# Kernel optimization log

Hardware: AMD Instinct MI355X
Metric: run time of the kernel (lower is better)

## Reference

```python
"""Two layers of a hybrid chunk-streaming encoder (parallel head groups: forgetting attention + multi-head latent attention, memory cross-attention, squared-ReLU MLP), run for a first-chunk group and a later-chunk group with shared weights.

Layer l (pre-RMSNorm, plain residual adds):
  h = rmsnorm(x)
  z = h @ w_in[l]   columns = [fox q | fox k | fox v | fox forget logits | mla q-latent | mla kv-latent | mla rotary key]
  fox: 8 heads x 64, frame-causal softmax attention with logit[t,s] += sum_{s<j<=t} log f[j]
  mla: 4 heads, q/kv low-rank latents (RMSNorm), nope 128 + decoupled rotary 64, v 128, chunk-causal mask (CHUNK=64)
  x += [fox_out (512) | mla_out (512)] @ w_out[l]
  x += memory cross-attention(rmsnorm(x), 256 memory tokens, 4 heads x 256)
  x += relu(rmsnorm(x) @ w_up[l])**2 @ w_down[l]
y = rmsnorm(x, norm_final)

Inputs: x_prompt (BATCH, SEQ, D_MODEL), x_sample (DEC_BATCH, DEC_SEQ, D_MODEL), mem_prompt (BATCH, 256, D_MODEL),
  cache_fox_k / cache_fox_v (DEPTH, DEC_BATCH, PAST_LEN, 8, 64), cache_fox_logf (DEPTH, DEC_BATCH, PAST_LEN, 8),
  cache_mla_ckv (DEPTH, DEC_BATCH, PAST_LEN, 128), cache_mla_krope (DEPTH, DEC_BATCH, PAST_LEN, 64),
  cache_mem_k / cache_mem_v (DEPTH, DEC_BATCH, 256, 4, 256), then the weights.

Returns (y_prompt, y_sample,
  fox_k_p, fox_v_p (DEPTH, BATCH, SEQ, 8, 64), fox_logf_p (DEPTH, BATCH, SEQ, 8),
  mla_ckv_p (DEPTH, BATCH, SEQ, 128), mla_krope_p (DEPTH, BATCH, SEQ, 64),
  mem_k_p, mem_v_p (DEPTH, BATCH, 256, 4, 256),
  fox_k_s, fox_v_s (DEPTH, DEC_BATCH, DEC_SEQ, 8, 64), fox_logf_s (DEPTH, DEC_BATCH, DEC_SEQ, 8),
  mla_ckv_s (DEPTH, DEC_BATCH, DEC_SEQ, 128), mla_krope_s (DEPTH, DEC_BATCH, DEC_SEQ, 64))
"""
import jax, jax.numpy as jnp
from jax import lax

D_MODEL = 1024
BATCH = 8
SEQ = 4096
DEPTH = 2
DEC_BATCH = 32
DEC_SEQ = 32
PAST_LEN = 2048

CHUNK = 64
Q_BLOCK = 128
MIX_WIDTH = D_MODEL
FOX_HEADS = 8
FOX_HEAD_DIM = MIX_WIDTH // 2 // FOX_HEADS
FOX_WIDTH = FOX_HEADS * FOX_HEAD_DIM
MLA_HEADS = 4
MLA_NOPE_DIM = 128
MLA_ROPE_DIM = 64
MLA_V_DIM = MIX_WIDTH // 2 // MLA_HEADS
MLA_WIDTH = MLA_HEADS * MLA_V_DIM
MLA_Q_RANK = 256
MLA_KV_RANK = 128
ROPE_THETA = 10000.0
N_MEM = 256
X_HEADS = 4
X_HEAD_DIM = D_MODEL // X_HEADS
D_FF = 4 * D_MODEL
EPS = 1e-6
FORGET_BIAS = 2.0
IN_SPLITS = [FOX_WIDTH, 2 * FOX_WIDTH, 3 * FOX_WIDTH, 3 * FOX_WIDTH + FOX_HEADS,
             3 * FOX_WIDTH + FOX_HEADS + MLA_Q_RANK,
             3 * FOX_WIDTH + FOX_HEADS + MLA_Q_RANK + MLA_KV_RANK]
IN_COLS = 3 * FOX_WIDTH + FOX_HEADS + MLA_Q_RANK + MLA_KV_RANK + MLA_ROPE_DIM


def rmsnorm(x, g):
    xf = x.astype(jnp.float32)
    y = xf * lax.rsqrt(jnp.mean(jnp.square(xf), axis=-1, keepdims=True) + EPS)
    return (y * g.astype(jnp.float32)).astype(x.dtype)


def rope(x, pos):
    half = x.shape[-1] // 2
    inv = ROPE_THETA ** (-jnp.arange(half, dtype=jnp.float32) / half)
    ang = pos.astype(jnp.float32)[:, None] * inv[None, :]
    shape = (1, x.shape[1]) + (1,) * (x.ndim - 3) + (half,)
    cos = jnp.cos(ang).reshape(shape)
    sin = jnp.sin(ang).reshape(shape)
    xf = x.astype(jnp.float32)
    x1, x2 = xf[..., :half], xf[..., half:]
    return jnp.concatenate([x1 * cos - x2 * sin, x2 * cos + x1 * sin], axis=-1).astype(x.dtype)


def attend(q, k, v, q_pos, k_pos, mask_kind, f_q=None, f_k=None):
    scale = q.shape[-1] ** -0.5
    s = jnp.einsum("bqhd,bkhd->bhqk", q, k).astype(jnp.float32) * scale
    if f_q is not None:
        s = s + (jnp.swapaxes(f_q, 1, 2)[:, :, :, None] - jnp.swapaxes(f_k, 1, 2)[:, :, None, :])
    if mask_kind == "frame":
        allowed = k_pos[None, :] <= q_pos[:, None]
    else:
        allowed = (k_pos[None, :] // CHUNK) <= (q_pos[:, None] // CHUNK)
    s = jnp.where(allowed[None, None], s, -jnp.inf)
    p = jax.nn.softmax(s, axis=-1)
    return jnp.einsum("bhqk,bkhd->bqhd", p.astype(v.dtype), v)


def sweep_attention(q, k, v, q_pos, k_pos, mask_kind, f_q=None, f_k=None):
    b, sq, h, _ = q.shape
    if sq % Q_BLOCK != 0:
        return attend(q, k, v, q_pos, k_pos, mask_kind, f_q, f_k)
    nb = sq // Q_BLOCK

    def to_blocks(a):
        return jnp.moveaxis(a.reshape((b, nb, Q_BLOCK) + a.shape[2:]), 1, 0)

    qb = to_blocks(q)
    pb = q_pos.reshape(nb, Q_BLOCK)
    if f_q is None:
        out = lax.map(lambda a: attend(a[0], k, v, a[1], k_pos, mask_kind), (qb, pb))
    else:
        out = lax.map(lambda a: attend(a[0], k, v, a[1], k_pos, mask_kind, a[2], f_k),
                      (qb, pb, to_blocks(f_q)))
    return jnp.moveaxis(out, 0, 1).reshape(b, sq, h, v.shape[-1])


def memory_kv(mem, g, w_mk, w_mv):
    b, n, _ = mem.shape
    m = rmsnorm(mem, g)
    return ((m @ w_mk).reshape(b, n, X_HEADS, X_HEAD_DIM),
            (m @ w_mv).reshape(b, n, X_HEADS, X_HEAD_DIM))


def cross_attention(h, mk, mv, w_xq, w_xo):
    b, s, _ = h.shape
    q = (h @ w_xq).reshape(b, s, X_HEADS, X_HEAD_DIM)
    sc = jnp.einsum("bqhd,bkhd->bhqk", q, mk).astype(jnp.float32) * (X_HEAD_DIM ** -0.5)
    p = jax.nn.softmax(sc, axis=-1)
    o = jnp.einsum("bhqk,bkhd->bqhd", p.astype(mv.dtype), mv)
    return o.reshape(b, s, X_HEADS * X_HEAD_DIM) @ w_xo


def setup_inputs(seed: int = 0) -> dict:
    key = jax.random.key(seed)
    ks = jax.random.split(key, 28)
    f32 = jnp.float32

    def nrm(i, shape, scale=1.0):
        return jax.random.normal(ks[i], shape, f32) * scale

    def gain(i, shape):
        return 1.0 + 0.1 * nrm(i, shape)

    return {
        "x_prompt": nrm(0, (BATCH, SEQ, D_MODEL)),
        "x_sample": nrm(1, (DEC_BATCH, DEC_SEQ, D_MODEL)),
        "mem_prompt": nrm(2, (BATCH, N_MEM, D_MODEL)),
        "cache_fox_k": nrm(3, (DEPTH, DEC_BATCH, PAST_LEN, FOX_HEADS, FOX_HEAD_DIM)),
        "cache_fox_v": nrm(4, (DEPTH, DEC_BATCH, PAST_LEN, FOX_HEADS, FOX_HEAD_DIM)),
        "cache_fox_logf": jax.nn.log_sigmoid(FORGET_BIAS + nrm(5, (DEPTH, DEC_BATCH, PAST_LEN, FOX_HEADS))),
        "cache_mla_ckv": nrm(6, (DEPTH, DEC_BATCH, PAST_LEN, MLA_KV_RANK)),
        "cache_mla_krope": nrm(7, (DEPTH, DEC_BATCH, PAST_LEN, MLA_ROPE_DIM)),
        "cache_mem_k": nrm(8, (DEPTH, DEC_BATCH, N_MEM, X_HEADS, X_HEAD_DIM)),
        "cache_mem_v": nrm(9, (DEPTH, DEC_BATCH, N_MEM, X_HEADS, X_HEAD_DIM)),
        "norm_mix": gain(10, (DEPTH, D_MODEL)),
        "w_in": nrm(11, (DEPTH, D_MODEL, IN_COLS), D_MODEL ** -0.5),
        "b_forget": FORGET_BIAS + 0.1 * nrm(12, (DEPTH, FOX_HEADS)),
        "mla_q_norm": gain(13, (DEPTH, MLA_Q_RANK)),
        "w_uq": nrm(14, (DEPTH, MLA_Q_RANK, MLA_HEADS * (MLA_NOPE_DIM + MLA_ROPE_DIM)), MLA_Q_RANK ** -0.5),
        "mla_kv_norm": gain(15, (DEPTH, MLA_KV_RANK)),
        "w_ukv": nrm(16, (DEPTH, MLA_KV_RANK, MLA_HEADS * (MLA_NOPE_DIM + MLA_V_DIM)), MLA_KV_RANK ** -0.5),
        "w_out": nrm(17, (DEPTH, MIX_WIDTH, D_MODEL), MIX_WIDTH ** -0.5),
        "norm_cross": gain(18, (DEPTH, D_MODEL)),
        "norm_mem": gain(19, (DEPTH, D_MODEL)),
        "w_xq": nrm(20, (DEPTH, D_MODEL, X_HEADS * X_HEAD_DIM), D_MODEL ** -0.5),
        "w_mk": nrm(21, (DEPTH, D_MODEL, X_HEADS * X_HEAD_DIM), D_MODEL ** -0.5),
        "w_mv": nrm(22, (DEPTH, D_MODEL, X_HEADS * X_HEAD_DIM), D_MODEL ** -0.5),
        "w_xo": nrm(23, (DEPTH, X_HEADS * X_HEAD_DIM, D_MODEL), (X_HEADS * X_HEAD_DIM) ** -0.5),
        "norm_mlp": gain(24, (DEPTH, D_MODEL)),
        "w_up": nrm(25, (DEPTH, D_MODEL, D_FF), D_MODEL ** -0.5),
        "w_down": nrm(26, (DEPTH, D_FF, D_MODEL), D_FF ** -0.5),
        "norm_final": gain(27, (D_MODEL,)),
    }


def reference(x_prompt, x_sample, mem_prompt, cache_fox_k, cache_fox_v, cache_fox_logf,
              cache_mla_ckv, cache_mla_krope, cache_mem_k, cache_mem_v,
              norm_mix, w_in, b_forget, mla_q_norm, w_uq, mla_kv_norm, w_ukv, w_out,
              norm_cross, norm_mem, w_xq, w_mk, w_mv, w_xo, norm_mlp, w_up, w_down, norm_final):

    def mixers(h, pos, l, past):
        b, s, _ = h.shape
        z = h @ w_in[l]
        q_f, k_f, v_f, g_f, c_q, c_kv, k_r = jnp.split(z, IN_SPLITS, axis=-1)
        q_f = q_f.reshape(b, s, FOX_HEADS, FOX_HEAD_DIM)
        k_f = k_f.reshape(b, s, FOX_HEADS, FOX_HEAD_DIM)
        v_f = v_f.reshape(b, s, FOX_HEADS, FOX_HEAD_DIM)
        logf = jax.nn.log_sigmoid((g_f + b_forget[l]).astype(jnp.float32))
        c_kv = rmsnorm(c_kv, mla_kv_norm[l])
        k_r = rope(k_r, pos)
        rows = (k_f, v_f, logf, c_kv, k_r)
        if past is None:
            kf, vf, lf, ckv, kr, k_pos = k_f, v_f, logf, c_kv, k_r, pos
        else:
            pk, pv, plf, pckv, pkr = past
            kf = jnp.concatenate([pk, k_f], axis=1)
            vf = jnp.concatenate([pv, v_f], axis=1)
            lf = jnp.concatenate([plf.astype(jnp.float32), logf], axis=1)
            ckv = jnp.concatenate([pckv, c_kv], axis=1)
            kr = jnp.concatenate([pkr, k_r], axis=1)
            k_pos = jnp.arange(pk.shape[1] + s)
        cum = jnp.cumsum(lf, axis=1)
        fox = sweep_attention(q_f, kf, vf, pos, k_pos, "frame", cum[:, -s:], cum)
        sk = ckv.shape[1]
        q_m = (rmsnorm(c_q, mla_q_norm[l]) @ w_uq[l]).reshape(b, s, MLA_HEADS, MLA_NOPE_DIM + MLA_ROPE_DIM)
        q_m = jnp.concatenate([q_m[..., :MLA_NOPE_DIM], rope(q_m[..., MLA_NOPE_DIM:], pos)], axis=-1)
        kv = (ckv @ w_ukv[l]).reshape(b, sk, MLA_HEADS, MLA_NOPE_DIM + MLA_V_DIM)
        k_m = jnp.concatenate([kv[..., :MLA_NOPE_DIM],
                               jnp.broadcast_to(kr[:, :, None, :], (b, sk, MLA_HEADS, MLA_ROPE_DIM))], axis=-1)
        mla = sweep_attention(q_m, k_m, kv[..., MLA_NOPE_DIM:], pos, k_pos, "chunk")
        mixed = jnp.concatenate([fox.reshape(b, s, FOX_WIDTH), mla.reshape(b, s, MLA_WIDTH)], axis=-1)
        return mixed @ w_out[l], rows

    def layer(x, pos, l, past, mk, mv):
        mix, rows = mixers(rmsnorm(x, norm_mix[l]), pos, l, past)
        x = x + mix
        x = x + cross_attention(rmsnorm(x, norm_cross[l]), mk, mv, w_xq[l], w_xo[l])
        hm = rmsnorm(x, norm_mlp[l])
        x = x + jnp.square(jax.nn.relu(hm @ w_up[l])) @ w_down[l]
        return x, rows

    pos_p = jnp.arange(x_prompt.shape[1])
    pos_s = cache_fox_k.shape[2] + jnp.arange(x_sample.shape[1])
    xp, xs = x_prompt, x_sample
    rows_p, rows_s, mk_p, mv_p = [], [], [], []
    for l in range(DEPTH):
        mk, mv = memory_kv(mem_prompt, norm_mem[l], w_mk[l], w_mv[l])
        xp, rp = layer(xp, pos_p, l, None, mk, mv)
        past = (cache_fox_k[l], cache_fox_v[l], cache_fox_logf[l], cache_mla_ckv[l], cache_mla_krope[l])
        xs, rs = layer(xs, pos_s, l, past, cache_mem_k[l], cache_mem_v[l])
        rows_p.append(rp)
        rows_s.append(rs)
        mk_p.append(mk)
        mv_p.append(mv)

    def stack(rows, i):
        return jnp.stack([r[i] for r in rows])

    y_prompt = rmsnorm(xp, norm_final)
    y_sample = rmsnorm(xs, norm_final)
    return (y_prompt, y_sample,
            stack(rows_p, 0), stack(rows_p, 1), stack(rows_p, 2), stack(rows_p, 3), stack(rows_p, 4),
            jnp.stack(mk_p), jnp.stack(mv_p),
            stack(rows_s, 0), stack(rows_s, 1), stack(rows_s, 2), stack(rows_s, 3), stack(rows_s, 4))
```

## Files before the change

### kernel.hip

```cpp
#include <hip/hip_runtime.h>
#include <hip/hip_cooperative_groups.h>
#include <stdint.h>
#include <string.h>
#include <stdio.h>
namespace cg = cooperative_groups;

#ifndef COOP
#define COOP 1
#endif

#ifndef FOX_KT
#define FOX_KT 128
#endif
#ifndef FOX_PF
#define FOX_PF true
#endif
#ifndef MLA_PF
#define MLA_PF true
#endif
#ifndef LB_MIN
#define LB_MIN 2
#endif
#ifndef BM_BIG
#define BM_BIG 256
#endif
#define DI __device__ __forceinline__
typedef unsigned short u16;
typedef short s16x8 __attribute__((ext_vector_type(8)));
typedef short s16x4 __attribute__((ext_vector_type(4)));
typedef __bf16 bfx8 __attribute__((ext_vector_type(8)));
typedef __bf16 bfx2 __attribute__((ext_vector_type(2)));
typedef float f32x16 __attribute__((ext_vector_type(16)));
typedef float f32x4 __attribute__((ext_vector_type(4)));
typedef float f32x2 __attribute__((ext_vector_type(2)));
typedef unsigned u32x4 __attribute__((ext_vector_type(4)));
typedef unsigned u32x2 __attribute__((ext_vector_type(2)));

constexpr int DM = 1024, NB = 8, SEQ = 4096, NL = 2, DB = 32, DS = 32, PAST = 2048;
constexpr int TP = NB * SEQ;
constexpr int TS = DB * DS;
constexpr int TT = TP + TS;
constexpr int SKS = PAST + DS;
constexpr int KROWS = TP + DB * SKS;
constexpr int INC = 1992, INP = 2048;
constexpr int NMEM = 256, MB = NB + DB;
constexpr int DFF = 4096;

constexpr size_t O_Y = 0;
constexpr size_t O_FKP = (size_t)TT * DM;
constexpr size_t O_FVP = O_FKP + (size_t)NL * TP * 512;
constexpr size_t O_FLP = O_FVP + (size_t)NL * TP * 512;
constexpr size_t O_CKP = O_FLP + (size_t)NL * TP * 8;
constexpr size_t O_KRP = O_CKP + (size_t)NL * TP * 128;
constexpr size_t O_MKP = O_KRP + (size_t)NL * TP * 64;
constexpr size_t O_MVP = O_MKP + (size_t)NL * NB * NMEM * 1024;
constexpr size_t O_FKS = O_MVP + (size_t)NL * NB * NMEM * 1024;
constexpr size_t O_FVS = O_FKS + (size_t)NL * TS * 512;
constexpr size_t O_FLS = O_FVS + (size_t)NL * TS * 512;
constexpr size_t O_CKS = O_FLS + (size_t)NL * TS * 8;
constexpr size_t O_KRS = O_CKS + (size_t)NL * TS * 128;
constexpr size_t O_END = O_KRS + (size_t)NL * TS * 64;

constexpr size_t al256(size_t x) { return (x + 255) / 256 * 256; }
constexpr size_t WE_IN = 0;
constexpr size_t WE_UQ = WE_IN + (size_t)INP * 1024;
constexpr size_t WE_UKV = WE_UQ + (size_t)768 * 256;
constexpr size_t WE_OUT = WE_UKV + (size_t)1024 * 128;
constexpr size_t WE_XQ = WE_OUT + (size_t)1024 * 1024;
constexpr size_t WE_MKV = WE_XQ + (size_t)1024 * 1024;
constexpr size_t WE_XO = WE_MKV + (size_t)2048 * 1024;
constexpr size_t WE_UP = WE_XO + (size_t)1024 * 1024;
constexpr size_t WE_DN = WE_UP + (size_t)4096 * 1024;
constexpr size_t WE_LAYER = WE_DN + (size_t)1024 * 4096;
constexpr size_t WS_WT = 0;
constexpr size_t WS_ROPE = al256(WS_WT + WE_LAYER * 2 * NL);
constexpr size_t WS_ACTA = al256(WS_ROPE + (size_t)4096 * 32 * 8);
constexpr size_t WS_QF = al256(WS_ACTA + (size_t)TT * 1024 * 2);
constexpr size_t WS_FOXK = al256(WS_QF + (size_t)TT * 512 * 2);
constexpr size_t WS_FOXV = al256(WS_FOXK + (size_t)KROWS * 512 * 2);
constexpr size_t WS_CUM = al256(WS_FOXV + (size_t)KROWS * 512 * 2);
constexpr size_t WS_ZC = al256(WS_CUM + (size_t)KROWS * 8 * 4);
constexpr size_t WS_CQN = al256(WS_ZC + (size_t)TT * 448 * 4);
constexpr size_t WS_CKV = al256(WS_CQN + (size_t)TT * 256 * 2);
constexpr size_t WS_KROPE = al256(WS_CKV + (size_t)KROWS * 128 * 2);
constexpr size_t WS_MEMK = al256(WS_KROPE + (size_t)KROWS * 64 * 2);
constexpr size_t WS_MEMV = al256(WS_MEMK + (size_t)NL * MB * NMEM * 1024 * 2);
constexpr size_t WS_HMEM = al256(WS_MEMV + (size_t)NL * MB * NMEM * 1024 * 2);
constexpr size_t WS_R1 = al256(WS_HMEM + (size_t)NL * NB * NMEM * 1024 * 2);
constexpr size_t R1_KV = 0;
constexpr size_t R1_QM = al256((size_t)KROWS * 1024 * 2);
constexpr size_t R1_U = 0;
constexpr size_t R1_XQ = 0;
constexpr size_t WS_BAR = al256(WS_R1 + (size_t)TT * 4096 * 2);
constexpr size_t WS_END = al256(WS_BAR + 3456 * 4);
static_assert(R1_QM + (size_t)TT * 768 * 2 <= (size_t)TT * 4096 * 2, "R1 overflow");

constexpr int SMEM_BYTES = 65536;

struct Params {
  const float* in[28];
  float* out;
  char* ws;
  int wv;
  int pad;
};

DI int get_bid() { int t = blockIdx.x; asm volatile("" : "+s"(t)); return t; }
DI int get_nblk() { int t = gridDim.x; asm volatile("" : "+s"(t)); return t; }
DI int lane_id() { return (int)__builtin_amdgcn_mbcnt_hi(~0u, __builtin_amdgcn_mbcnt_lo(~0u, 0u)); }
DI int get_tid(int wv) { int t = (wv << 6) | lane_id(); asm volatile("" : "+v"(t)); return t; }
DI unsigned pk2(float a, float b) { f32x2 v = {a, b}; return __builtin_bit_cast(unsigned, __builtin_convertvector(v, bfx2)); }
DI u16 f2bf(float a) { return (u16)(pk2(a, 0.f) & 0xffffu); }
DI f32x16 mfma(s16x8 a, s16x8 b, f32x16 c) {
  return __builtin_amdgcn_mfma_f32_32x32x16_bf16(__builtin_bit_cast(bfx8, a), __builtin_bit_cast(bfx8, b), c, 0, 0, 0);
}
DI int crow(int i, int h) { return (i & 3) + 8 * (i >> 2) + 4 * h; }
DI float wave_sum(float v) {
#pragma unroll
  for (int m = 32; m >= 1; m >>= 1) v += __shfl_xor(v, m);
  return v;
}
DI float xhalf_max(float v) {
  auto rr = __builtin_amdgcn_permlane32_swap(__float_as_uint(v), __float_as_uint(v), false, false);
  return fmaxf(__uint_as_float(rr[0]), __uint_as_float(rr[1]));
}
DI float xhalf_sum(float v) {
  auto rr = __builtin_amdgcn_permlane32_swap(__float_as_uint(v), __float_as_uint(v), false, false);
  return __uint_as_float(rr[0]) + __uint_as_float(rr[1]);
}
DI int tok_krow(int tok) {
  if (tok < TP) return tok;
  const int s = tok - TP;
  return TP + (s >> 5) * SKS + PAST + (s & 31);
}
DI int tok_pos(int tok) { return tok < TP ? (tok & (SEQ - 1)) : PAST + ((tok - TP) & 31); }

enum { EPI_IN = 0, EPI_MEM, EPI_UQ, EPI_KV, EPI_RESID, EPI_XQ, EPI_UP, EPI_RESID0 };

template <int EPI, int MI>
DI void epilogue(const Params& P, int l, f32x16 (&acc)[MI][2], int mw, int nw, int r, int h) {
  float* out = P.out;
  char* ws = P.ws;
  if constexpr (EPI == EPI_IN) {
    u16* qf = (u16*)(ws + WS_QF);
    u16* fk = (u16*)(ws + WS_FOXK);
    u16* fv = (u16*)(ws + WS_FOXV);
    float* zc = (float*)(ws + WS_ZC);
    const float* bfg = P.in[12] + l * 8;
#pragma unroll
    for (int mi = 0; mi < MI; mi++) {
#pragma unroll
      for (int i = 0; i < 16; i++) {
        const int row = mw + mi * 32 + crow(i, h);
        const int kr = tok_krow(row);
        const bool isp = row < TP;
        const size_t orow = isp ? ((size_t)l * TP + row) : ((size_t)l * TS + (row - TP));
#pragma unroll
        for (int ni = 0; ni < 2; ni++) {
          const int col = nw + ni * 32 + r;
          const float v = acc[mi][ni][i];
          if (col < 512) {
            qf[(size_t)row * 512 + col] = f2bf(v);
          } else if (col < 1024) {
            const int c = col - 512;
            out[(isp ? O_FKP : O_FKS) + orow * 512 + c] = v;
            fk[(size_t)kr * 512 + c] = f2bf(v);
          } else if (col < 1536) {
            const int c = col - 1024;
            out[(isp ? O_FVP : O_FVS) + orow * 512 + c] = v;
            fv[(size_t)kr * 512 + c] = f2bf(v);
          } else if (col < 1544) {
            const int c = col - 1536;
            const float g = v + bfg[c];
            const float ls = fminf(g, 0.f) - __logf(1.f + __expf(-fabsf(g)));
            out[(isp ? O_FLP : O_FLS) + orow * 8 + c] = ls;
          } else if (col < INC) {
            zc[(size_t)row * 448 + (col - 1544)] = v;
          }
        }
      }
    }
  } else if constexpr (EPI == EPI_MEM) {
    u16* mk = (u16*)(ws + WS_MEMK);
    u16* mv = (u16*)(ws + WS_MEMV);
#pragma unroll
    for (int mi = 0; mi < MI; mi++) {
#pragma unroll
      for (int i = 0; i < 16; i++) {
        const int row = mw + mi * 32 + crow(i, h);
#pragma unroll
        for (int ni = 0; ni < 2; ni++) {
          const int col = nw + ni * 32 + r;
          const float v = acc[mi][ni][i];
          const int c = col & 1023;
          const size_t oidx = ((size_t)l * (NB * NMEM) + row) * 1024 + c;
          const size_t bidx = ((size_t)l * (MB * NMEM) + row) * 1024 + c;
          if (col < 1024) { out[O_MKP + oidx] = v; mk[bidx] = f2bf(v); }
          else { out[O_MVP + oidx] = v; mv[bidx] = f2bf(v); }
        }
      }
    }
  } else if constexpr (EPI == EPI_UQ) {
    u16* qm = (u16*)(ws + WS_R1 + R1_QM);
    const f32x2* rt = (const f32x2*)(ws + WS_ROPE);
    const bool isrope = (nw % 192) == 128;
#pragma unroll
    for (int mi = 0; mi < MI; mi++) {
#pragma unroll
      for (int i = 0; i < 16; i++) {
        const int row = mw + mi * 32 + crow(i, h);
        float x1 = acc[mi][0][i], x2 = acc[mi][1][i];
        if (isrope) {
          const f32x2 cs = rt[tok_pos(row) * 32 + r];
          const float o1 = x1 * cs[0] - x2 * cs[1];
          const float o2 = x2 * cs[0] + x1 * cs[1];
          x1 = o1; x2 = o2;
        }
        qm[(size_t)row * 768 + nw + r] = f2bf(x1);
        qm[(size_t)row * 768 + nw + 32 + r] = f2bf(x2);
      }
    }
  } else if constexpr (EPI == EPI_KV || EPI == EPI_XQ || EPI == EPI_UP) {
    u16* dst; int ld;
    if constexpr (EPI == EPI_KV) { dst = (u16*)(ws + WS_R1 + R1_KV); ld = 1024; }
    else if constexpr (EPI == EPI_XQ) { dst = (u16*)(ws + WS_R1 + R1_XQ); ld = 1024; }
    else { dst = (u16*)(ws + WS_R1 + R1_U); ld = DFF; }
    const bool odd = r & 1;
    const int colb = nw + (r & ~1);
#pragma unroll
    for (int mi = 0; mi < MI; mi++) {
#pragma unroll
      for (int i = 0; i < 16; i += 2) {
        const int row = mw + mi * 32 + crow(i, h) + (odd ? 1 : 0);
#pragma unroll
        for (int ni = 0; ni < 2; ni++) {
          float v0 = acc[mi][ni][i], v1 = acc[mi][ni][i + 1];
          if constexpr (EPI == EPI_UP) { v0 = fmaxf(v0, 0.f); v0 = v0 * v0; v1 = fmaxf(v1, 0.f); v1 = v1 * v1; }
          const float send = odd ? v0 : v1;
          const float recv = __int_as_float(__builtin_amdgcn_mov_dpp(__float_as_int(send), 0xB1, 0xF, 0xF, true));
          const unsigned w = odd ? pk2(recv, v1) : pk2(v0, recv);
          *(unsigned*)(dst + (size_t)row * ld + colb + ni * 32) = w;
        }
      }
    }
  } else if constexpr (EPI == EPI_RESID || EPI == EPI_RESID0) {
#pragma unroll
    for (int mi = 0; mi < MI; mi++) {
#pragma unroll
      for (int i = 0; i < 16; i++) {
        const int row = mw + mi * 32 + crow(i, h);
#pragma unroll
        for (int ni = 0; ni < 2; ni++) {
          unsafeAtomicAdd(out + (size_t)row * DM + nw + ni * 32 + r, EPI == EPI_RESID0 ? acc[mi][ni][i] * 0.f : acc[mi][ni][i]);
        }
      }
    }
  }
}

enum { MASK_NONE = 0, MASK_FRAME = 1, MASK_CHUNK = 2 };
struct AttnJob {
  const u16* Q; int ldq;
  const u16* K1; int ldk1;
  const u16* K2; int ldk2;
  const u16* V; int ldv;
  u16* O; int ldo;
  const float* cq;
  const float* ck;
  int nq, Sk, qpos0;
  float scale_log2;
  int wv;
};

template <int DQK, int D1, int DVT, int MASK, bool BIAS, bool PREFETCH, int LDQ, int LDK1, int LDK2, int LDV, int LDO, int KT>
DI void attn_block(const AttnJob& J, char* smem) {
  constexpr int KP = DQK * 2 + 16;
  constexpr int VP = DVT * 2;
  constexpr int CV = DVT / 8;
  constexpr int NKK = DQK / 16, NDV = DVT / 32;
  constexpr float LOG2E = 1.4426950408889634f;
  char* Ks = smem;
  char* Vs = smem + KT * KP;
  float* cks = (float*)(smem + KT * KP + KT * VP);
  const int tid = get_tid(J.wv), wave = tid >> 6, lane = tid & 63, r = lane & 31, h = lane >> 5;
  const int wq0 = wave * 32;
  const bool active = wq0 < J.nq;
  const int qi = wq0 + r;
  const int qpos = J.qpos0 + qi;
  const int wqmax = J.qpos0 + wq0 + 31;
  const int qmax = J.qpos0 + J.nq - 1;
  const int ntk = (J.Sk + KT - 1) / KT;
  int nt = ntk;
  if (MASK != MASK_NONE) { const int t2 = qmax / KT + 1; nt = t2 < ntk ? t2 : ntk; }

  s16x8 qf[NKK];
  {
    const u16* qp = J.Q + (size_t)qi * LDQ + h * 8;
#pragma unroll
    for (int kk = 0; kk < NKK; kk++) {
      if (active) qf[kk] = *(const s16x8*)(qp + kk * 16);
      else { s16x8 z = {0, 0, 0, 0, 0, 0, 0, 0}; qf[kk] = z; }
    }
  }
  float cqv = 0.f;
  if (BIAS) { if (active) cqv = J.cq[(size_t)qi * 8] * LOG2E; }

  f32x16 o[NDV];
#pragma unroll
  for (int d = 0; d < NDV; d++)
#pragma unroll
    for (int i = 0; i < 16; i++) o[d][i] = 0.f;
  float m_run = -1e30f, l_run = 0.f;

  constexpr int CK1 = D1 / 8, CK2 = (DQK - D1) / 8;
  constexpr int RP1 = 256 / CK1, NP1 = KT / RP1;
  constexpr int RP2 = CK2 ? 256 / (CK2 ? CK2 : 1) : 64, NP2 = CK2 ? KT / RP2 : 0;
  constexpr int RPV = 256 / CV, NPV = KT / RPV;
  u32x4 rk1[NP1], rk2[NP2 ? NP2 : 1], rv[NPV];
  float rck = 0.f;
  const int tq = (lane & 15) >> 2, tp = lane & 3, tblk = (lane >> 4) & 1;
  const int vswz = (DVT >= 128) ? tq : (tq >> 1);
  const int r1 = tid / CK1, c1 = tid % CK1;
  const int r2 = CK2 ? tid / (CK2 ? CK2 : 1) : 0, c2 = CK2 ? tid % (CK2 ? CK2 : 1) : 0;
  const int r3 = tid / CV, c3 = tid % CV;
  const unsigned k1o = (unsigned)(r1 * LDK1 + c1 * 8) * 2u;
  const unsigned k2o = (unsigned)(r2 * LDK2 + c2 * 8) * 2u;
  const unsigned vo = (unsigned)(r3 * LDV + c3 * 8) * 2u;
  const int k1so = r1 * KP + c1 * 16;
  const int k2so = r2 * KP + D1 * 2 + c2 * 16;
  const int vsw = (DVT >= 128) ? (r3 & 3) : ((r3 >> 1) & 1);
  const int vso = KT * KP + r3 * VP + (((c3 >> 2) ^ vsw) * 64) + (c3 & 3) * 16;
  const int vro = KT * KP + (4 * h + tq) * VP + (16 * tblk + 4 * tp) * 2;
  const int kro = r * KP + h * 16;

  auto load_tile = [&](int j) {
    const int kb = j * KT;
#pragma unroll
    for (int i = 0; i < NP1; i++) {
      u32x4 v = {0u, 0u, 0u, 0u};
      if (kb + r1 + i * RP1 < J.Sk) v = *(const u32x4*)((const char*)(J.K1 + (size_t)(kb + i * RP1) * LDK1) + k1o);
      rk1[i] = v;
    }
#pragma unroll
    for (int i = 0; i < NP2; i++) {
      u32x4 v = {0u, 0u, 0u, 0u};
      if (kb + r2 + i * RP2 < J.Sk) v = *(const u32x4*)((const char*)(J.K2 + (size_t)(kb + i * RP2) * LDK2) + k2o);
      rk2[i] = v;
    }
#pragma unroll
    for (int i = 0; i < NPV; i++) {
      u32x4 v = {0u, 0u, 0u, 0u};
      if (kb + r3 + i * RPV < J.Sk) v = *(const u32x4*)((const char*)(J.V + (size_t)(kb + i * RPV) * LDV) + vo);
      rv[i] = v;
    }
    if (BIAS) {
      if (tid < KT) { const int key = kb + tid; rck = key < J.Sk ? J.ck[(size_t)key * 8] * LOG2E : 0.f; }
    }
  };
  auto store_tile = [&]() {
    int a1 = k1so, a2 = k2so, a3 = vso;
    asm volatile("" : "+v"(a1), "+v"(a2), "+v"(a3));
#pragma unroll
    for (int i = 0; i < NP1; i++) *(u32x4*)(smem + a1 + i * RP1 * KP) = rk1[i];
#pragma unroll
    for (int i = 0; i < NP2; i++) *(u32x4*)(smem + a2 + i * RP2 * KP) = rk2[i];
#pragma unroll
    for (int i = 0; i < NPV; i++) *(u32x4*)(smem + a3 + i * RPV * VP) = rv[i];
    if (BIAS) { if (tid < KT) cks[tid] = rck; }
  };

  if (PREFETCH) load_tile(0);
  for (int j = 0; j < nt; j++) {
    __syncthreads();
    if (!PREFETCH) load_tile(j);
    store_tile();
    __syncthreads();
    if (PREFETCH) { if (j + 1 < nt) load_tile(j + 1); }
    const bool need = active && (MASK == MASK_NONE || j * KT <= wqmax);
    if (need) {
      int kro_l = kro, vro_l = vro;
      asm volatile("" : "+v"(kro_l), "+v"(vro_l));
      const char* krd = smem + kro_l;
      const bool needmask = (MASK == MASK_FRAME && j * KT + KT - 1 > J.qpos0 + wq0) || (j * KT + KT - 1 >= J.Sk);
      const int dq = (MASK == MASK_FRAME ? min(qpos, J.Sk - 1) : J.Sk - 1) - j * KT - 4 * h;
#pragma unroll
      for (int hb = 0; hb < KT / 32; hb++) {
        if (MASK == MASK_FRAME && j * KT + hb * 32 > wqmax) continue;
        f32x16 p;
#pragma unroll
        for (int i = 0; i < 16; i++) p[i] = 0.f;
#pragma unroll
        for (int kk = 0; kk < NKK; kk++) {
          const s16x8 kf = *(const s16x8*)(krd + hb * 32 * KP + kk * 32);
          p = mfma(kf, qf[kk], p);
        }
        if (BIAS) {
#pragma unroll
          for (int g = 0; g < 4; g++) {
            const f32x4 c0 = *(const f32x4*)(cks + hb * 32 + 8 * g + 4 * h);
#pragma unroll
            for (int e = 0; e < 4; e++) p[4 * g + e] = fmaf(p[4 * g + e], J.scale_log2, cqv - c0[e]);
          }
        } else {
#pragma unroll
          for (int i = 0; i < 16; i++) p[i] *= J.scale_log2;
        }
        if (needmask) {
#pragma unroll
          for (int i = 0; i < 16; i++) {
            const int cc = (i & 3) + 8 * (i >> 2) + 32 * hb;
            p[i] = (cc <= dq) ? p[i] : -1e30f;
          }
        }
        float mx = p[0];
#pragma unroll
        for (int i = 1; i < 16; i++) mx = fmaxf(mx, p[i]);
        mx = xhalf_max(mx);
        const float m_new = fmaxf(m_run, mx);
        const float alpha = __builtin_amdgcn_exp2f(m_run - m_new);
        m_run = m_new;
        float ps = 0.f;
#pragma unroll
        for (int i = 0; i < 16; i++) { p[i] = __builtin_amdgcn_exp2f(p[i] - m_new); ps += p[i]; }
        l_run = l_run * alpha + ps;
        if (__any(alpha != 1.f)) {
#pragma unroll
          for (int d = 0; d < NDV; d++)
#pragma unroll
            for (int i = 0; i < 16; i++) o[d][i] *= alpha;
        }
        s16x8 pb[2];
        {
          u32x4 w;
          w[0] = pk2(p[0], p[1]); w[1] = pk2(p[2], p[3]); w[2] = pk2(p[4], p[5]); w[3] = pk2(p[6], p[7]);
          pb[0] = __builtin_bit_cast(s16x8, w);
          w[0] = pk2(p[8], p[9]); w[1] = pk2(p[10], p[11]); w[2] = pk2(p[12], p[13]); w[3] = pk2(p[14], p[15]);
          pb[1] = __builtin_bit_cast(s16x8, w);
        }
#pragma unroll
        for (int d = 0; d < NDV; d++) {
          const char* vb = smem + (vro_l + ((d ^ vswz) * 64)) + hb * 32 * VP;
#pragma unroll
          for (int s = 0; s < 2; s++) {
            const s16x4 lo = __builtin_amdgcn_ds_read_tr16_b64_v4i16(
                (__attribute__((address_space(3))) s16x4*)(uintptr_t)(vb + (16 * s) * VP));
            const s16x4 hi = __builtin_amdgcn_ds_read_tr16_b64_v4i16(
                (__attribute__((address_space(3))) s16x4*)(uintptr_t)(vb + (16 * s + 8) * VP));
            const s16x8 vf = __builtin_shufflevector(lo, hi, 0, 1, 2, 3, 4, 5, 6, 7);
            o[d] = mfma(vf, pb[s], o[d]);
          }
        }
      }
    }
  }
  const float lt = xhalf_sum(l_run);
  if (active && qi < J.nq) {
    const float inv = 1.f / lt;
    u16* op = J.O + (size_t)qi * LDO + 4 * h;
#pragma unroll
    for (int d = 0; d < NDV; d++) {
#pragma unroll
      for (int g = 0; g < 4; g++) {
        u32x2 w;
        w[0] = pk2(o[d][4 * g] * inv, o[d][4 * g + 1] * inv);
        w[1] = pk2(o[d][4 * g + 2] * inv, o[d][4 * g + 3] * inv);
        *(u32x2*)(op + d * 32 + 8 * g) = w;
      }
    }
  }
}

template <int NR, bool F32OUT>
DI void rms_rows(const float* __restrict__ xbase, size_t rstride, int nvalid, const float* __restrict__ g, void* dbase, size_t dstride, int lane) {
  f32x4 v[NR][4];
#pragma unroll
  for (int j = 0; j < NR; j++)
#pragma unroll
    for (int i = 0; i < 4; i++) {
      if (j < nvalid) v[j][i] = *(const f32x4*)(xbase + (size_t)j * rstride + i * 256 + lane * 4);
      else { f32x4 z = {0.f, 0.f, 0.f, 0.f}; v[j][i] = z; }
    }
  f32x4 gg[4];
#pragma unroll
  for (int i = 0; i < 4; i++) gg[i] = *(const f32x4*)(g + i * 256 + lane * 4);
#pragma unroll
  for (int j = 0; j < NR; j++) {
    float ss = 0.f;
#pragma unroll
    for (int i = 0; i < 4; i++) ss += v[j][i][0] * v[j][i][0] + v[j][i][1] * v[j][i][1] + v[j][i][2] * v[j][i][2] + v[j][i][3] * v[j][i][3];
    ss = wave_sum(ss);
    const float rs = rsqrtf(ss * (1.f / 1024.f) + 1e-6f);
    if (j < nvalid) {
#pragma unroll
      for (int i = 0; i < 4; i++) {
        if (F32OUT) {
          f32x4 w;
          w[0] = v[j][i][0] * rs * gg[i][0]; w[1] = v[j][i][1] * rs * gg[i][1]; w[2] = v[j][i][2] * rs * gg[i][2]; w[3] = v[j][i][3] * rs * gg[i][3];
          *(f32x4*)((float*)dbase + (size_t)j * dstride + i * 256 + lane * 4) = w;
        } else {
          u32x2 w;
          w[0] = pk2(v[j][i][0] * rs * gg[i][0], v[j][i][1] * rs * gg[i][1]);
          w[1] = pk2(v[j][i][2] * rs * gg[i][2], v[j][i][3] * rs * gg[i][3]);
          *(u32x2*)((u16*)dbase + (size_t)j * dstride + i * 256 + lane * 4) = w;
        }
      }
    }
  }
}

DI void cvt_job(const float* __restrict__ src, u16* __restrict__ dst, int nseg, size_t seglen, size_t sstride, size_t dstride, int wv) {
  const size_t upseg = seglen / 8;
  const size_t total = upseg * nseg;
  const size_t stride = (size_t)get_nblk() * 256;
  for (size_t u0 = (size_t)get_bid() * 256 + get_tid(wv); u0 < total; u0 += 4 * stride) {
    f32x4 a[4], b[4];
    size_t so[4], dd[4];
#pragma unroll
    for (int q = 0; q < 4; q++) {
      const size_t u = u0 + q * stride;
      const size_t uu = u < total ? u : u0;
      const size_t sg = uu / upseg, off = (uu - sg * upseg) * 8;
      so[q] = sg * sstride + off; dd[q] = sg * dstride + off;
      a[q] = *(const f32x4*)(src + so[q]);
      b[q] = *(const f32x4*)(src + so[q] + 4);
    }
#pragma unroll
    for (int q = 0; q < 4; q++) {
      if (u0 + q * stride < total) {
        u32x4 w;
        w[0] = pk2(a[q][0], a[q][1]); w[1] = pk2(a[q][2], a[q][3]); w[2] = pk2(b[q][0], b[q][1]); w[3] = pk2(b[q][2], b[q][3]);
        *(u32x4*)(dst + dd[q]) = w;
      }
    }
  }
}

DI void transpose_job(const float* __restrict__ src, u16* __restrict__ dst, int K, int N, int Npad, int& rot, char* smem, int wv) {
  float* tile = (float*)smem;
  const int tk = K / 64, tn = Npad / 64, ntiles = tk * tn;
  const int G = get_nblk();
  const int tid = get_tid(wv);
  for (int t = (get_bid() + G - (rot % G)) % G; t < ntiles; t += G) {
    const int k0 = (t % tk) * 64, n0 = (t / tk) * 64;
    float v[16];
#pragma unroll
    for (int i = 0; i < 16; i++) {
      const int k = i * 4 + (tid >> 6), n = tid & 63;
      v[i] = (n0 + n < N) ? src[(size_t)(k0 + k) * N + n0 + n] : 0.f;
    }
    __syncthreads();
#pragma unroll
    for (int i = 0; i < 16; i++) {
      const int k = i * 4 + (tid >> 6), n = tid & 63;
      tile[k * 65 + n] = v[i];
    }
    __syncthreads();
#pragma unroll
    for (int i = 0; i < 8; i++) {
      const int n = i * 8 + (tid >> 5), k = (tid & 31) * 2;
      *(unsigned*)(dst + (size_t)(n0 + n) * K + k0 + k) = pk2(tile[k * 65 + n], tile[(k + 1) * 65 + n]);
    }
  }
  rot += ntiles;
}

DI u16* wt_ptr(const Params& P, int l, size_t eoff) { return (u16*)(P.ws + WS_WT) + (size_t)l * WE_LAYER + eoff; }

DI void phase_prep(const Params& P, char* smem) {
  const int tid = get_tid(P.wv), lane = tid & 63;
  const int gw = get_bid() * 4 + (tid >> 6), nw = get_nblk() * 4;
  int rot = 0;
  for (int l = 0; l < NL; l++) {
    transpose_job(P.in[11] + (size_t)l * 1024 * INC, wt_ptr(P, l, WE_IN), 1024, INC, INP, rot, smem, P.wv);
    transpose_job(P.in[14] + (size_t)l * 256 * 768, wt_ptr(P, l, WE_UQ), 256, 768, 768, rot, smem, P.wv);
    transpose_job(P.in[16] + (size_t)l * 128 * 1024, wt_ptr(P, l, WE_UKV), 128, 1024, 1024, rot, smem, P.wv);
    transpose_job(P.in[17] + (size_t)l * 1024 * 1024, wt_ptr(P, l, WE_OUT), 1024, 1024, 1024, rot, smem, P.wv);
    transpose_job(P.in[20] + (size_t)l * 1024 * 1024, wt_ptr(P, l, WE_XQ), 1024, 1024, 1024, rot, smem, P.wv);
    transpose_job(P.in[21] + (size_t)l * 1024 * 1024, wt_ptr(P, l, WE_MKV), 1024, 1024, 1024, rot, smem, P.wv);
    transpose_job(P.in[22] + (size_t)l * 1024 * 1024, wt_ptr(P, l, WE_MKV) + (size_t)1024 * 1024, 1024, 1024, 1024, rot, smem, P.wv);
    transpose_job(P.in[23] + (size_t)l * 1024 * 1024, wt_ptr(P, l, WE_XO), 1024, 1024, 1024, rot, smem, P.wv);
    transpose_job(P.in[25] + (size_t)l * 1024 * 4096, wt_ptr(P, l, WE_UP), 1024, 4096, 4096, rot, smem, P.wv);
    transpose_job(P.in[26] + (size_t)l * 4096 * 1024, wt_ptr(P, l, WE_DN), 4096, 1024, 1024, rot, smem, P.wv);
  }
  {
    f32x2* rt = (f32x2*)(P.ws + WS_ROPE);
    for (int i = get_bid() * 256 + tid; i < 4096 * 32; i += get_nblk() * 256) {
      const int pos = i >> 5, j = i & 31;
      const float inv = powf(10000.f, -(float)j / 32.f);
      const float ang = (float)pos * inv;
      f32x2 cs; cs[0] = cosf(ang); cs[1] = sinf(ang);
      rt[i] = cs;
    }
  }
  for (int l = 0; l < NL; l++) {
    const size_t seg = (size_t)DB * NMEM * 1024;
    cvt_job(P.in[8] + l * seg, (u16*)(P.ws + WS_MEMK) + ((size_t)l * MB + NB) * NMEM * 1024, 1, seg, 0, 0, P.wv);
    cvt_job(P.in[9] + l * seg, (u16*)(P.ws + WS_MEMV) + ((size_t)l * MB + NB) * NMEM * 1024, 1, seg, 0, 0, P.wv);
  }
  for (int rr = gw; rr < NL * NB * NMEM; rr += nw) {
    const int l = rr / (NB * NMEM), row = rr % (NB * NMEM);
    rms_rows<1, false>(P.in[2] + (size_t)row * 1024, 0, 1, P.in[19] + l * 1024, (u16*)(P.ws + WS_HMEM) + (size_t)rr * 1024, 0, lane);
  }
  {
    const size_t n4 = (size_t)TT * 256;
    const size_t np4 = (size_t)TP * 256;
    const size_t stride = (size_t)get_nblk() * 256;
    for (size_t i0 = (size_t)get_bid() * 256 + tid; i0 < n4; i0 += 4 * stride) {
      f32x4 v[4];
#pragma unroll
      for (int q = 0; q < 4; q++) {
        const size_t i = i0 + q * stride;
        const size_t ii = i < n4 ? i : i0;
        v[q] = (ii < np4) ? *(const f32x4*)(P.in[0] + ii * 4) : *(const f32x4*)(P.in[1] + (ii - np4) * 4);
      }
#pragma unroll
      for (int q = 0; q < 4; q++) {
        const size_t i = i0 + q * stride;
        if (i < n4) *(f32x4*)(P.out + i * 4) = v[q];
      }
    }
  }
}

DI void phase_norm(const Params& P, const float* g, int cache_layer) {
  const int tid = get_tid(P.wv), lane = tid & 63;
  const int gw = get_bid() * 4 + (tid >> 6), nw = get_nblk() * 4;
  u16* h = (u16*)(P.ws + WS_ACTA);
  for (int row = gw; row < TT; row += 4 * nw) {
    const int nv = (TT - row + nw - 1) / nw;
    rms_rows<4, false>(P.out + (size_t)row * 1024, (size_t)nw * 1024, nv < 4 ? nv : 4, g, h + (size_t)row * 1024, (size_t)nw * 1024, lane);
  }
  if (cache_layer >= 0) {
    const int l = cache_layer;
    cvt_job(P.in[3] + (size_t)l * DB * PAST * 512, (u16*)(P.ws + WS_FOXK) + (size_t)TP * 512, DB, (size_t)PAST * 512, (size_t)PAST * 512, (size_t)SKS * 512, P.wv);
    cvt_job(P.in[4] + (size_t)l * DB * PAST * 512, (u16*)(P.ws + WS_FOXV) + (size_t)TP * 512, DB, (size_t)PAST * 512, (size_t)PAST * 512, (size_t)SKS * 512, P.wv);
    cvt_job(P.in[6] + (size_t)l * DB * PAST * 128, (u16*)(P.ws + WS_CKV) + (size_t)TP * 128, DB, (size_t)PAST * 128, (size_t)PAST * 128, (size_t)SKS * 128, P.wv);
    cvt_job(P.in[7] + (size_t)l * DB * PAST * 64, (u16*)(P.ws + WS_KROPE) + (size_t)TP * 64, DB, (size_t)PAST * 64, (size_t)PAST * 64, (size_t)SKS * 64, P.wv);
  }
}

DI void phase_final(const Params& P) {
  const int tid = get_tid(P.wv), lane = tid & 63;
  const int gw = get_bid() * 4 + (tid >> 6), nw = get_nblk() * 4;
  const float* g = P.in[27];
  for (int row = gw; row < TT; row += 4 * nw) {
    const int nv = (TT - row + nw - 1) / nw;
    rms_rows<4, true>(P.out + (size_t)row * 1024, (size_t)nw * 1024, nv < 4 ? nv : 4, g, P.out + (size_t)row * 1024, (size_t)nw * 1024, lane);
  }
}

DI void phase_post(const Params& P, int l, char* smem) {
  const int tid = get_tid(P.wv), lane = tid & 63;
  const int gw = get_bid() * 4 + (tid >> 6), nw = get_nblk() * 4;
  const float* zc = (const float*)(P.ws + WS_ZC);
  u16* cqn = (u16*)(P.ws + WS_CQN);
  u16* ckv = (u16*)(P.ws + WS_CKV);
  u16* krp = (u16*)(P.ws + WS_KROPE);
  const f32x2* rt = (const f32x2*)(P.ws + WS_ROPE);
  const float* gq = P.in[13] + l * 256;
  const float* gkv = P.in[15] + l * 128;
  for (int tok0 = gw; tok0 < TT; tok0 += 4 * nw) {
    f32x4 vq[4]; f32x2 vk[4]; float vr[4];
#pragma unroll
    for (int j = 0; j < 4; j++) {
      const int tk = tok0 + j * nw;
      const float* z = zc + (size_t)(tk < TT ? tk : tok0) * 448;
      vq[j] = *(const f32x4*)(z + lane * 4);
      vk[j] = *(const f32x2*)(z + 256 + lane * 2);
      vr[j] = z[384 + lane];
    }
    const f32x4 ggq = *(const f32x4*)(gq + lane * 4);
    const f32x2 ggk = *(const f32x2*)(gkv + lane * 2);
#pragma unroll
    for (int j = 0; j < 4; j++) {
      const int tok = tok0 + j * nw;
      if (tok >= TT) break;
      const bool isp = tok < TP;
      const size_t orow = isp ? ((size_t)l * TP + tok) : ((size_t)l * TS + (tok - TP));
      const int kr = tok_krow(tok);
      {
        const f32x4 v = vq[j];
        const float ss = wave_sum(v[0] * v[0] + v[1] * v[1] + v[2] * v[2] + v[3] * v[3]);
        const float rs = rsqrtf(ss * (1.f / 256.f) + 1e-6f);
        u32x2 w;
        w[0] = pk2(v[0] * rs * ggq[0], v[1] * rs * ggq[1]);
        w[1] = pk2(v[2] * rs * ggq[2], v[3] * rs * ggq[3]);
        *(u32x2*)(cqn + (size_t)tok * 256 + lane * 4) = w;
      }
      {
        const f32x2 v = vk[j];
        const float ss = wave_sum(v[0] * v[0] + v[1] * v[1]);
        const float rs = rsqrtf(ss * (1.f / 128.f) + 1e-6f);
        f32x2 o; o[0] = v[0] * rs * ggk[0]; o[1] = v[1] * rs * ggk[1];
        *(f32x2*)(P.out + (isp ? O_CKP : O_CKS) + orow * 128 + lane * 2) = o;
        *(unsigned*)(ckv + (size_t)kr * 128 + lane * 2) = pk2(o[0], o[1]);
      }
      {
        const float x = vr[j];
        const float y = __shfl_xor(x, 32);
        const f32x2 cs = rt[tok_pos(tok) * 32 + (lane & 31)];
        const float o = (lane < 32) ? (x * cs[0] - y * cs[1]) : (x * cs[0] + y * cs[1]);
        P.out[(isp ? O_KRP : O_KRS) + orow * 64 + lane] = o;
        krp[(size_t)kr * 64 + lane] = f2bf(o);
      }
    }
  }
  float* cum = (float*)(P.ws + WS_CUM);
  float* wtot = (float*)smem;
  const int wave = tid >> 6;
  for (int it = get_bid(); it < NB + DB; it += get_nblk()) {
    const bool isp = it < NB;
    const int b = isp ? it : it - NB;
    const int ppt = isp ? 16 : 9;
    const int npos = isp ? SEQ : SKS;
    const float* srcA; const float* srcB; int nA;
    size_t krow0;
    if (isp) { srcA = P.out + O_FLP + ((size_t)l * TP + (size_t)b * SEQ) * 8; srcB = srcA; nA = SEQ; krow0 = (size_t)b * SEQ; }
    else {
      srcA = P.in[5] + ((size_t)l * DB + b) * PAST * 8;
      srcB = P.out + O_FLS + ((size_t)l * TS + (size_t)b * DS) * 8 - (size_t)PAST * 8;
      nA = PAST; krow0 = (size_t)TP + (size_t)b * SKS;
    }
    const int p0 = tid * ppt;
    f32x4 va[16], vb[16];
#pragma unroll
    for (int j = 0; j < 16; j++) {
      const int p = p0 + j;
      f32x4 z = {0.f, 0.f, 0.f, 0.f};
      va[j] = z; vb[j] = z;
      if (j < ppt && p < npos) {
        const float* s = (p < nA ? srcA : srcB) + (size_t)p * 8;
        va[j] = *(const f32x4*)s; vb[j] = *(const f32x4*)(s + 4);
      }
    }
#pragma unroll
    for (int j = 1; j < 16; j++) { va[j] += va[j - 1]; vb[j] += vb[j - 1]; }
    f32x4 ta = va[15], tb = vb[15];
#pragma unroll
    for (int d = 1; d < 64; d <<= 1) {
#pragma unroll
      for (int e = 0; e < 4; e++) {
        const float ua = __shfl_up(ta[e], d), ub = __shfl_up(tb[e], d);
        if (lane >= d) { ta[e] += ua; tb[e] += ub; }
      }
    }
    __syncthreads();
    if (lane == 63) { *(f32x4*)(wtot + wave * 8) = ta; *(f32x4*)(wtot + wave * 8 + 4) = tb; }
    __syncthreads();
    f32x4 pa = ta - va[15], pb = tb - vb[15];
    for (int w2 = 0; w2 < wave; w2++) { pa += *(const f32x4*)(wtot + w2 * 8); pb += *(const f32x4*)(wtot + w2 * 8 + 4); }
#pragma unroll
    for (int j = 0; j < 16; j++) {
      const int p = p0 + j;
      if (j < ppt && p < npos) {
        float* d = cum + (krow0 + p) * 8;
        *(f32x4*)d = va[j] + pa; *(f32x4*)(d + 4) = vb[j] + pb;
      }
    }
  }
}

template <int EPI, int BM>
DI void gemm_phase(const Params& P, int l, const u16* __restrict__ A, int lda, const u16* __restrict__ Bt, int ldb, int K, int M, int N,
                   char* smem, int& rot) {
  constexpr int MI = BM / 64;
  constexpr int STAGE = (BM + 128) * 64;
  constexpr int NSLOT = 65536 / STAGE;
  constexpr int DEPTH = NSLOT - 1;
  constexpr int GPS = MI + 2;
  constexpr int SM = (BM == 256) ? 4 : 8, SNN = 64 / SM;
  const int tid = get_tid(P.wv), wave = tid >> 6, lane = tid & 63, r = lane & 31, h = lane >> 5;
  const int wm = wave >> 1, wn = wave & 1;
  const int TM = M / BM, TN = N >> 7;
  const int G = get_nblk();
  const int bid = get_bid();
  const bool sup = (G == 512) && ((TN % SNN) == 0) && ((TM % SM) == 0);
  const int SN = TN / SNN;
  const int nunits = sup ? (TM / SM) * SN : TM * TN;
  const int ustep = sup ? 8 : G;
  const int slot8 = bid >> 3;
  int u = sup ? (int)((bid + 8 - (rot & 7)) & 7) : (int)((bid + G - (rot % G)) % G);
  rot += nunits;
  if (u >= nunits) return;
  const int lrow = tid >> 2, lc = tid & 3;
  const int pc = (lc ^ ((tid >> 4) & 3)) * 8;
  const int nk = K >> 5;
  const int sw = (r >> 2) & 3;
  const int xo0 = ((0 + h) ^ sw) * 16, xo1 = ((2 + h) ^ sw) * 16;
  const int aro = (wm * (BM / 2) + r) * 64, bro = BM * 64 + (wn * 64 + r) * 64;
  auto tile_of = [&](int uu, int& m0, int& n0) {
    if (sup) { const int sm = uu / SN, sn = uu - sm * SN; m0 = (sm * SM + (slot8 / SNN)) * BM; n0 = (sn * SNN + (slot8 % SNN)) << 7; }
    else { const int mt = uu / TN; m0 = mt * BM; n0 = (uu - mt * TN) << 7; }
  };
  auto issue = [&](int m0, int n0, int ks, int slot) {
    const u16* ag = A + (size_t)(m0 + lrow) * lda + pc + ks * 32;
    const u16* bg = Bt + (size_t)(n0 + lrow) * ldb + pc + ks * 32;
    char* dst = smem + slot * STAGE + tid * 16;
#pragma unroll
    for (int i = 0; i < MI; i++)
      __builtin_amdgcn_global_load_lds((const unsigned*)(ag + (size_t)i * 64 * lda), (__attribute__((address_space(3))) unsigned*)(dst + i * 4096), 16, 0, 0);
#pragma unroll
    for (int i = 0; i < 2; i++)
      __builtin_amdgcn_global_load_lds((const unsigned*)(bg + (size_t)i * 64 * ldb), (__attribute__((address_space(3))) unsigned*)(dst + BM * 64 + i * 4096), 16, 0, 0);
  };
  int m0, n0;
  tile_of(u, m0, n0);
  int ui = u, ki = 0, mi0 = m0, ni0 = n0;
  bool idone = false;
  int pend = 0;
  unsigned g = 0;
  asm volatile("s_waitcnt vmcnt(0) lgkmcnt(0)" ::: "memory");
  __builtin_amdgcn_s_barrier();
#pragma unroll 1
  for (int s = 0; s < DEPTH; s++) {
    if (!idone) {
      issue(mi0, ni0, ki, (g + pend) % NSLOT);
      pend++;
      if (++ki == nk) { ki = 0; ui += ustep; if (ui < nunits) tile_of(ui, mi0, ni0); else idone = true; }
    }
  }
  while (true) {
    f32x16 acc[MI][2];
#pragma unroll
    for (int a = 0; a < MI; a++)
#pragma unroll
      for (int b = 0; b < 2; b++)
#pragma unroll
        for (int i = 0; i < 16; i++) acc[a][b][i] = 0.f;
#pragma unroll 1
    for (int kt = 0; kt < nk; kt++) {
      if (DEPTH == 3) {
        if (pend >= 3) asm volatile("s_waitcnt vmcnt(8)" ::: "memory");
        else if (pend == 2) asm volatile("s_waitcnt vmcnt(4)" ::: "memory");
        else asm volatile("s_waitcnt vmcnt(0)" ::: "memory");
      } else {
        asm volatile("s_waitcnt vmcnt(0)" ::: "memory");
      }
      asm volatile("s_waitcnt lgkmcnt(0)" ::: "memory");
      __builtin_amdgcn_s_barrier();
      if (DEPTH == 1) pend = 0;
      if (!idone) {
        issue(mi0, ni0, ki, (g + (DEPTH == 1 ? 1 : pend)) % NSLOT);
        if (DEPTH == 1) pend = 1;
        if (++ki == nk) { ki = 0; ui += ustep; if (ui < nunits) tile_of(ui, mi0, ni0); else idone = true; }
      } else {
        if (DEPTH != 1) pend--;
      }
      const char* sb = smem + (g % NSLOT) * STAGE;
      g++;
      {
        s16x8 a[MI], a2[MI];
#pragma unroll
        for (int i = 0; i < MI; i++) { a[i] = *(const s16x8*)(sb + aro + i * 32 * 64 + xo0); a2[i] = *(const s16x8*)(sb + aro + i * 32 * 64 + xo1); }
        const s16x8 b0 = *(const s16x8*)(sb + bro + xo0);
        const s16x8 b1 = *(const s16x8*)(sb + bro + 32 * 64 + xo0);
        const s16x8 b2 = *(const s16x8*)(sb + bro + xo1);
        const s16x8 b3 = *(const s16x8*)(sb + bro + 32 * 64 + xo1);
#pragma unroll
        for (int i = 0; i < MI; i++) { acc[i][0] = mfma(a[i], b0, acc[i][0]); acc[i][1] = mfma(a[i], b1, acc[i][1]); }
#pragma unroll
        for (int i = 0; i < MI; i++) { acc[i][0] = mfma(a2[i], b2, acc[i][0]); acc[i][1] = mfma(a2[i], b3, acc[i][1]); }
      }
    }
    epilogue<EPI, MI>(P, l, acc, m0 + wm * (BM / 2), n0 + wn * 64, r, h);
    u += ustep;
    if (u >= nunits) break;
    tile_of(u, m0, n0);
  }
  asm volatile("s_waitcnt vmcnt(0) lgkmcnt(0)" ::: "memory");
}

DI void phase_attn(const Params& P, int l, char* smem) {
  const u16* qf = (const u16*)(P.ws + WS_QF);
  const u16* fk = (const u16*)(P.ws + WS_FOXK);
  const u16* fv = (const u16*)(P.ws + WS_FOXV);
  const float* cum = (const float*)(P.ws + WS_CUM);
  const u16* qm = (const u16*)(P.ws + WS_R1 + R1_QM);
  const u16* kv = (const u16*)(P.ws + WS_R1 + R1_KV);
  const u16* krp = (const u16*)(P.ws + WS_KROPE);
  u16* mixed = (u16*)(P.ws + WS_ACTA);
  constexpr float LOG2E = 1.4426950408889634f;
  const int total = 384 + 32 * 96;
  for (int t = get_bid(); t < total; t += get_nblk()) {
    bool isfox, issample; int b, hd, qb = 0;
    if (t < 256) { isfox = true; issample = true; b = t >> 3; hd = t & 7; }
    else if (t < 384) { isfox = false; issample = true; const int u = t - 256; b = u >> 2; hd = u & 3; }
    else {
      const int u = t - 384; const int grp = u / 96; int w = u % 96; qb = 31 - grp; issample = false;
      if (w < 32) { isfox = false; b = w >> 2; hd = w & 3; }
      else { w -= 32; isfox = true; b = w >> 3; hd = w & 7; }
    }
    AttnJob J;
    J.wv = P.wv;
    size_t tok0, krow0;
    if (issample) { tok0 = (size_t)TP + (size_t)b * DS; krow0 = (size_t)TP + (size_t)b * SKS; J.nq = DS; J.Sk = SKS; J.qpos0 = PAST; }
    else { tok0 = (size_t)b * SEQ + (size_t)qb * 128; krow0 = (size_t)b * SEQ; J.nq = 128; J.Sk = SEQ; J.qpos0 = qb * 128; }
    if (isfox) {
      J.Q = qf + tok0 * 512 + hd * 64; J.ldq = 512;
      J.K1 = fk + krow0 * 512 + hd * 64; J.ldk1 = 512; J.K2 = J.K1; J.ldk2 = 512;
      J.V = fv + krow0 * 512 + hd * 64; J.ldv = 512;
      J.O = mixed + tok0 * 1024 + hd * 64; J.ldo = 1024;
      J.cq = cum + (krow0 + (size_t)J.qpos0) * 8 + hd;
      J.ck = cum + krow0 * 8 + hd;
      J.scale_log2 = 0.125f * LOG2E;
      attn_block<64, 64, 64, MASK_FRAME, true, FOX_PF, 512, 512, 512, 512, 1024, FOX_KT>(J, smem);
    } else {
      J.Q = qm + tok0 * 768 + hd * 192; J.ldq = 768;
      J.K1 = kv + krow0 * 1024 + hd * 256; J.ldk1 = 1024;
      J.K2 = krp + krow0 * 64; J.ldk2 = 64;
      J.V = kv + krow0 * 1024 + hd * 256 + 128; J.ldv = 1024;
      J.O = mixed + tok0 * 1024 + 512 + hd * 128; J.ldo = 1024;
      J.cq = nullptr; J.ck = nullptr;
      J.scale_log2 = 0.07216878364870322f * LOG2E;
      attn_block<192, 128, 128, MASK_CHUNK, false, MLA_PF, 768, 1024, 64, 1024, 1024, 64>(J, smem);
    }
  }
}

DI void phase_cross(const Params& P, int l, char* smem) {
  const u16* xq = (const u16*)(P.ws + WS_R1 + R1_XQ);
  const u16* mk = (const u16*)(P.ws + WS_MEMK) + (size_t)l * MB * NMEM * 1024;
  const u16* mv = (const u16*)(P.ws + WS_MEMV) + (size_t)l * MB * NMEM * 1024;
  u16* xo = (u16*)(P.ws + WS_ACTA);
  constexpr float LOG2E = 1.4426950408889634f;
  const int nsamp = DB * 4 * 2;
  const int total = nsamp + 256 * 4 * 2;
  for (int t = get_bid(); t < total; t += get_nblk()) {
    AttnJob J;
    J.wv = P.wv;
    size_t tok0; int mb, hd, half;
    if (t < nsamp) { const int b = t >> 3; hd = (t >> 1) & 3; half = t & 1; tok0 = (size_t)TP + (size_t)b * DS; mb = NB + b; J.nq = DS; }
    else { const int u = t - nsamp; const int qbk = u >> 3; hd = (u >> 1) & 3; half = u & 1; tok0 = (size_t)qbk * 128; mb = qbk >> 5; J.nq = 128; }
    J.Sk = NMEM; J.qpos0 = 0;
    J.Q = xq + tok0 * 1024 + hd * 256; J.ldq = 1024;
    J.K1 = mk + (size_t)mb * NMEM * 1024 + hd * 256; J.ldk1 = 1024; J.K2 = J.K1; J.ldk2 = 1024;
    J.V = mv + (size_t)mb * NMEM * 1024 + hd * 256 + half * 128; J.ldv = 1024;
    J.O = xo + tok0 * 1024 + hd * 256 + half * 128; J.ldo = 1024;
    J.cq = nullptr; J.ck = nullptr;
    J.scale_log2 = 0.0625f * LOG2E;
    attn_block<256, 256, 128, MASK_NONE, false, false, 1024, 1024, 1024, 1024, 1024, 64>(J, smem);
  }
}

#define XB_TMO      128
#define XB_XCNT(j)  (256  + 64 * (j))
#define XB_XSUB(j)  (1280 + 64 * (j))
#define XB_XGEN(j)  (2304 + 64 * (j))
#define XB_TOP      3328
#define XB_TOPGEN   3392
#define XCD_BAR_WORDS 3456
#define XB_SPIN_CAP (1u << 20)
DI unsigned xb_ld(unsigned* p) { return __hip_atomic_load(p, __ATOMIC_RELAXED, __HIP_MEMORY_SCOPE_AGENT); }
DI unsigned xb_add(unsigned* p, unsigned v) { return __hip_atomic_fetch_add(p, v, __ATOMIC_RELAXED, __HIP_MEMORY_SCOPE_AGENT); }
DI unsigned xb_xcc_id() { return (unsigned)__builtin_amdgcn_s_getreg((3 << 11) | 20) & 0xFu; }
#define XB_SPIN(cond, bar) do { unsigned _sp = 0; while (cond) { __builtin_amdgcn_s_sleep(1); \
    if ((++_sp & 255u) == 0u) { if (xb_ld(&(bar)[XB_TMO])) break; if (_sp > XB_SPIN_CAP) { atomicAdd(&(bar)[XB_TMO], 1u); break; } } } } while (0)
DI void xb_census(unsigned* bar, unsigned x, unsigned& nloc, unsigned& nx) {
  const unsigned G = gridDim.x;
  unsigned sum, cnt, mine, sp = 0u;
  for (;;) {
    sum = 0u; cnt = 0u; mine = 0u;
#pragma unroll
    for (unsigned j = 0; j < 16; ++j) { const unsigned c = xb_ld(&bar[XB_XCNT(j)]); sum += c; cnt += (c > 0u) ? 1u : 0u; mine = (j == x) ? c : mine; }
    if (sum == G) break;
    __builtin_amdgcn_s_sleep(1);
    if ((++sp & 255u) == 0u) { if (xb_ld(&bar[XB_TMO])) break; if (sp > XB_SPIN_CAP) { atomicAdd(&bar[XB_TMO], 1u); break; } }
  }
  nloc = mine > 0u ? mine : 1u; nx = cnt > 0u ? cnt : 1u;
}
DI void xcd_barrier(unsigned* bar, unsigned x, unsigned nloc, unsigned nx, int wv) {
  asm volatile("s_waitcnt vmcnt(0)" ::: "memory");
  __syncthreads();
  if (wv == 0 && lane_id() == 0) {
    __builtin_amdgcn_s_waitcnt(0);
    const unsigned old = xb_add(&bar[XB_XSUB(x)], 1u);
    const unsigned gen = old / nloc;
    if (old + 1u == (gen + 1u) * nloc) {
      __builtin_amdgcn_fence(__ATOMIC_RELEASE, "agent");
      asm volatile("s_waitcnt vmcnt(0)" ::: "memory");
      const unsigned og = xb_add(&bar[XB_TOP], 1u);
      const unsigned tg = og / nx;
      if (og + 1u == (tg + 1u) * nx) xb_add(&bar[XB_TOPGEN], 1u);
      else XB_SPIN(xb_ld(&bar[XB_TOPGEN]) == tg, bar);
      __builtin_amdgcn_fence(__ATOMIC_ACQUIRE, "agent");
      xb_add(&bar[XB_XGEN(x)], 1u);
      asm volatile("s_waitcnt vmcnt(0)" ::: "memory");
    } else {
      XB_SPIN(xb_ld(&bar[XB_XGEN(x)]) == gen, bar);
      __builtin_amdgcn_fence(__ATOMIC_ACQUIRE, "agent");
      asm volatile("s_waitcnt vmcnt(0)" ::: "memory");
    }
  }
  __syncthreads();
}

constexpr int NPHASE = 2 + 13 * NL;

DI void run_phase(const Params& P, int ph, char* smem, bool dup = false) {
  if (ph == 0) { phase_prep(P, smem); return; }
  if (ph == NPHASE - 1) { phase_final(P); return; }
  const int l = (ph - 1) / 13, k = (ph - 1) % 13;
  char* ws = P.ws;
  const u16* actA = (const u16*)(ws + WS_ACTA);
  int rot = 0;
  switch (k) {
    case 0: phase_norm(P, P.in[10] + l * 1024, l); break;
    case 1:
      gemm_phase<EPI_IN, BM_BIG>(P, l, actA, 1024, wt_ptr(P, l, WE_IN), 1024, 1024, TT, INP, smem, rot);
      if (l == 0) {
        for (int l2 = 0; l2 < NL; l2++)
          gemm_phase<EPI_MEM, 128>(P, l2, (const u16*)(ws + WS_HMEM) + (size_t)l2 * NB * NMEM * 1024, 1024, wt_ptr(P, l2, WE_MKV), 1024, 1024,
                              NB * NMEM, 2048, smem, rot);
      }
      break;
    case 2: phase_post(P, l, smem); break;
    case 3:
      gemm_phase<EPI_KV, 128>(P, l, (const u16*)(ws + WS_CKV), 128, wt_ptr(P, l, WE_UKV), 128, 128, KROWS, 1024, smem, rot);
      gemm_phase<EPI_UQ, 128>(P, l, (const u16*)(ws + WS_CQN), 256, wt_ptr(P, l, WE_UQ), 256, 256, TT, 768, smem, rot);
      break;
    case 4: phase_attn(P, l, smem); break;
    case 5: if (dup) gemm_phase<EPI_RESID0, 128>(P, l, actA, 1024, wt_ptr(P, l, WE_OUT), 1024, 1024, TT, 1024, smem, rot); else gemm_phase<EPI_RESID, 128>(P, l, actA, 1024, wt_ptr(P, l, WE_OUT), 1024, 1024, TT, 1024, smem, rot); break;
    case 6: phase_norm(P, P.in[18] + l * 1024, -1); break;
    case 7: gemm_phase<EPI_XQ, 128>(P, l, actA, 1024, wt_ptr(P, l, WE_XQ), 1024, 1024, TT, 1024, smem, rot); break;
    case 8: phase_cross(P, l, smem); break;
    case 9: if (dup) gemm_phase<EPI_RESID0, 128>(P, l, actA, 1024, wt_ptr(P, l, WE_XO), 1024, 1024, TT, 1024, smem, rot); else gemm_phase<EPI_RESID, 128>(P, l, actA, 1024, wt_ptr(P, l, WE_XO), 1024, 1024, TT, 1024, smem, rot); break;
    case 10: phase_norm(P, P.in[24] + l * 1024, -1); break;
    case 11: gemm_phase<EPI_UP, BM_BIG>(P, l, actA, 1024, wt_ptr(P, l, WE_UP), 1024, 1024, TT, DFF, smem, rot); break;
    case 12: if (dup) gemm_phase<EPI_RESID0, 128>(P, l, (const u16*)(ws + WS_R1 + R1_U), DFF, wt_ptr(P, l, WE_DN), DFF, DFF, TT, 1024, smem, rot); else gemm_phase<EPI_RESID, 128>(P, l, (const u16*)(ws + WS_R1 + R1_U), DFF, wt_ptr(P, l, WE_DN), DFF, DFF, TT, 1024, smem, rot); break;
  }
}

__global__ void __launch_bounds__(256, LB_MIN) mega(Params P, int ph_lo, int ph_hi) {
  __shared__ __attribute__((aligned(16))) char smem[SMEM_BYTES];
  cg::grid_group grid = cg::this_grid();
  if (ph_hi > 4096) grid.sync();
  unsigned* bar = (unsigned*)(P.ws + WS_BAR);
  const unsigned xb_x = xb_xcc_id();
  unsigned xb_nloc = 1u, xb_nx = 1u;
  if (threadIdx.x == 0) { (void)xb_add(&bar[XB_XCNT(xb_x)], 1u); xb_census(bar, xb_x, xb_nloc, xb_nx); }
  xb_nloc = __builtin_amdgcn_readfirstlane(xb_nloc);
  xb_nx = __builtin_amdgcn_readfirstlane(xb_nx);
  unsigned xb_pack = xb_nloc | (xb_nx << 16) | (xb_x << 24) | ((unsigned)__builtin_amdgcn_readfirstlane(threadIdx.x >> 6) << 28);
  asm volatile("" : "+s"(xb_pack));
  for (int ph = ph_lo; ph < ph_hi; ph++) {
    Params Q = P;
    unsigned pk = xb_pack;
    asm volatile("" : "+s"(Q.out), "+s"(Q.ws), "+s"(pk));
    Q.wv = (int)(pk >> 28);
    run_phase(Q, ph, smem);
    if (ph + 1 < ph_hi) {
      unsigned pk2 = xb_pack;
      asm volatile("" : "+s"(pk2));
      xcd_barrier((unsigned*)(Q.ws + WS_BAR), (pk2 >> 24) & 0xfu, pk2 & 0xffffu, (pk2 >> 16) & 0xffu, (int)(pk2 >> 28));
    }
  }
}

extern "C" void kernel_launch(void* const* d_in, const int* in_sizes, int n_in, void* d_out, int out_size, void* d_ws,
                              size_t ws_size, hipStream_t stream) {
  static int grid_blocks = 0;
  if (!grid_blocks) {
    int dev = 0, cus = 0, per_cu = 0;
    hipGetDevice(&dev);
    hipDeviceGetAttribute(&cus, hipDeviceAttributeMultiprocessorCount, dev);
    hipOccupancyMaxActiveBlocksPerMultiprocessor(&per_cu, mega, 256, 0);
    if (per_cu < 1) per_cu = 1;
    if (per_cu > 2) per_cu = 2;
    grid_blocks = cus * per_cu;
  }
  if (n_in != 28 || (size_t)out_size != O_END || ws_size < WS_END) {
    fprintf(stderr, "kernel_launch: shape/ws mismatch n_in %d out %d (want %zu) ws %zu (want %zu)\n", n_in, out_size, (size_t)O_END, ws_size, (size_t)WS_END);
    return;
  }
  Params p;
  memset(&p, 0, sizeof(p));
  for (int i = 0; i < 28; i++) p.in[i] = (const float*)d_in[i];
  p.out = (float*)d_out;
  p.ws = (char*)d_ws;
  hipMemsetAsync((char*)d_ws + WS_BAR, 0, XCD_BAR_WORDS * 4, stream);
  int lo = 0, hi = NPHASE;
  void* args[] = {&p, &lo, &hi};
  hipError_t e = hipLaunchCooperativeKernel((void*)mega, dim3(grid_blocks), dim3(256), args, 0, stream);
  if (e != hipSuccess) fprintf(stderr, "cooperative launch failed: %s (grid %d)\n", hipGetErrorString(e), grid_blocks);
}
```

Baseline: 6.210 ms.

## Switch megakernel to 512-thread blocks with 256x256 GEMM tiles and 128KB LDS

Moves the persistent cooperative kernel from two 256-thread blocks per CU to one 512-thread block per CU with 128KB dynamic shared memory. The GEMM phase now uses 256x256 tiles with 8 waves, a 4-slot LDS ring, and software-pipelined LDS fragment loads that overlap the second half-K MFMAs with the next loads. The XCD-aware tile mapping is reworked for a 256-block grid, and attention and cross-attention query blocks grow to 256 rows. The goal is more operand reuse per loaded tile and less global traffic, at the cost of lower occupancy, higher register pressure and coarser load balancing.

```diff
diff --git a/kernel.hip b/kernel.hip
--- a/kernel.hip
+++ b/kernel.hip
@@ -24,6 +24,7 @@
 #ifndef BM_BIG
 #define BM_BIG 256
 #endif
+constexpr int NTHR = 512, NWV = 8;
 #define DI __device__ __forceinline__
 typedef unsigned short u16;
 typedef short s16x8 __attribute__((ext_vector_type(8)));
@@ -95,7 +96,7 @@
 constexpr size_t WS_END = al256(WS_BAR + 3456 * 4);
 static_assert(R1_QM + (size_t)TT * 768 * 2 <= (size_t)TT * 4096 * 2, "R1 overflow");
 
-constexpr int SMEM_BYTES = 65536;
+constexpr int SMEM_BYTES = 131072;
 
 struct Params {
   const float* in[28];
@@ -313,9 +314,9 @@
   float m_run = -1e30f, l_run = 0.f;
 
   constexpr int CK1 = D1 / 8, CK2 = (DQK - D1) / 8;
-  constexpr int RP1 = 256 / CK1, NP1 = KT / RP1;
-  constexpr int RP2 = CK2 ? 256 / (CK2 ? CK2 : 1) : 64, NP2 = CK2 ? KT / RP2 : 0;
-  constexpr int RPV = 256 / CV, NPV = KT / RPV;
+  constexpr int RP1 = NTHR / CK1, NP1 = KT / RP1;
+  constexpr int RP2 = CK2 ? NTHR / (CK2 ? CK2 : 1) : 64, NP2 = CK2 ? KT / RP2 : 0;
+  constexpr int RPV = NTHR / CV, NPV = KT / RPV;
   u32x4 rk1[NP1], rk2[NP2 ? NP2 : 1], rv[NPV];
   float rck = 0.f;
   const int tq = (lane & 15) >> 2, tp = lane & 3, tblk = (lane >> 4) & 1;
@@ -511,8 +512,8 @@
 DI void cvt_job(const float* __restrict__ src, u16* __restrict__ dst, int nseg, size_t seglen, size_t sstride, size_t dstride, int wv) {
   const size_t upseg = seglen / 8;
   const size_t total = upseg * nseg;
-  const size_t stride = (size_t)get_nblk() * 256;
-  for (size_t u0 = (size_t)get_bid() * 256 + get_tid(wv); u0 < total; u0 += 4 * stride) {
+  const size_t stride = (size_t)get_nblk() * NTHR;
+  for (size_t u0 = (size_t)get_bid() * NTHR + get_tid(wv); u0 < total; u0 += 4 * stride) {
     f32x4 a[4], b[4];
     size_t so[4], dd[4];
 #pragma unroll
@@ -542,22 +543,22 @@
   const int tid = get_tid(wv);
   for (int t = (get_bid() + G - (rot % G)) % G; t < ntiles; t += G) {
     const int k0 = (t % tk) * 64, n0 = (t / tk) * 64;
-    float v[16];
-#pragma unroll
-    for (int i = 0; i < 16; i++) {
-      const int k = i * 4 + (tid >> 6), n = tid & 63;
+    float v[8];
+#pragma unroll
+    for (int i = 0; i < 8; i++) {
+      const int k = i * 8 + (tid >> 6), n = tid & 63;
       v[i] = (n0 + n < N) ? src[(size_t)(k0 + k) * N + n0 + n] : 0.f;
     }
     __syncthreads();
 #pragma unroll
-    for (int i = 0; i < 16; i++) {
-      const int k = i * 4 + (tid >> 6), n = tid & 63;
+    for (int i = 0; i < 8; i++) {
+      const int k = i * 8 + (tid >> 6), n = tid & 63;
       tile[k * 65 + n] = v[i];
     }
     __syncthreads();
 #pragma unroll
-    for (int i = 0; i < 8; i++) {
-      const int n = i * 8 + (tid >> 5), k = (tid & 31) * 2;
+    for (int i = 0; i < 4; i++) {
+      const int n = i * 16 + (tid >> 5), k = (tid & 31) * 2;
       *(unsigned*)(dst + (size_t)(n0 + n) * K + k0 + k) = pk2(tile[k * 65 + n], tile[(k + 1) * 65 + n]);
     }
   }
@@ -568,7 +569,7 @@
 
 DI void phase_prep(const Params& P, char* smem) {
   const int tid = get_tid(P.wv), lane = tid & 63;
-  const int gw = get_bid() * 4 + (tid >> 6), nw = get_nblk() * 4;
+  const int gw = get_bid() * NWV + (tid >> 6), nw = get_nblk() * NWV;
   int rot = 0;
   for (int l = 0; l < NL; l++) {
     transpose_job(P.in[11] + (size_t)l * 1024 * INC, wt_ptr(P, l, WE_IN), 1024, INC, INP, rot, smem, P.wv);
@@ -584,7 +585,7 @@
   }
   {
     f32x2* rt = (f32x2*)(P.ws + WS_ROPE);
-    for (int i = get_bid() * 256 + tid; i < 4096 * 32; i += get_nblk() * 256) {
+    for (int i = get_bid() * NTHR + tid; i < 4096 * 32; i += get_nblk() * NTHR) {
       const int pos = i >> 5, j = i & 31;
       const float inv = powf(10000.f, -(float)j / 32.f);
       const float ang = (float)pos * inv;
@@ -604,8 +605,8 @@
   {
     const size_t n4 = (size_t)TT * 256;
     const size_t np4 = (size_t)TP * 256;
-    const size_t stride = (size_t)get_nblk() * 256;
-    for (size_t i0 = (size_t)get_bid() * 256 + tid; i0 < n4; i0 += 4 * stride) {
+    const size_t stride = (size_t)get_nblk() * NTHR;
+    for (size_t i0 = (size_t)get_bid() * NTHR + tid; i0 < n4; i0 += 4 * stride) {
       f32x4 v[4];
 #pragma unroll
       for (int q = 0; q < 4; q++) {
@@ -624,7 +625,7 @@
 
 DI void phase_norm(const Params& P, const float* g, int cache_layer) {
   const int tid = get_tid(P.wv), lane = tid & 63;
-  const int gw = get_bid() * 4 + (tid >> 6), nw = get_nblk() * 4;
+  const int gw = get_bid() * NWV + (tid >> 6), nw = get_nblk() * NWV;
   u16* h = (u16*)(P.ws + WS_ACTA);
   for (int row = gw; row < TT; row += 4 * nw) {
     const int nv = (TT - row + nw - 1) / nw;
@@ -641,7 +642,7 @@
 
 DI void phase_final(const Params& P) {
   const int tid = get_tid(P.wv), lane = tid & 63;
-  const int gw = get_bid() * 4 + (tid >> 6), nw = get_nblk() * 4;
+  const int gw = get_bid() * NWV + (tid >> 6), nw = get_nblk() * NWV;
   const float* g = P.in[27];
   for (int row = gw; row < TT; row += 4 * nw) {
     const int nv = (TT - row + nw - 1) / nw;
@@ -651,7 +652,7 @@
 
 DI void phase_post(const Params& P, int l, char* smem) {
   const int tid = get_tid(P.wv), lane = tid & 63;
-  const int gw = get_bid() * 4 + (tid >> 6), nw = get_nblk() * 4;
+  const int gw = get_bid() * NWV + (tid >> 6), nw = get_nblk() * NWV;
   const float* zc = (const float*)(P.ws + WS_ZC);
   u16* cqn = (u16*)(P.ws + WS_CQN);
   u16* ckv = (u16*)(P.ws + WS_CKV);
@@ -760,52 +761,54 @@
   }
 }
 
-template <int EPI, int BM>
+template <int EPI>
 DI void gemm_phase(const Params& P, int l, const u16* __restrict__ A, int lda, const u16* __restrict__ Bt, int ldb, int K, int M, int N,
                    char* smem, int& rot) {
-  constexpr int MI = BM / 64;
-  constexpr int STAGE = (BM + 128) * 64;
-  constexpr int NSLOT = 65536 / STAGE;
+  constexpr int MI = 4;
+  constexpr int STAGE = 32768;
+  constexpr int NSLOT = SMEM_BYTES / STAGE;
   constexpr int DEPTH = NSLOT - 1;
-  constexpr int GPS = MI + 2;
-  constexpr int SM = (BM == 256) ? 4 : 8, SNN = 64 / SM;
+  constexpr int GPS = 4;
+  static_assert(NSLOT == 4, "ring waits are written for 4 slots");
   const int tid = get_tid(P.wv), wave = tid >> 6, lane = tid & 63, r = lane & 31, h = lane >> 5;
-  const int wm = wave >> 1, wn = wave & 1;
-  const int TM = M / BM, TN = N >> 7;
+  const int wm = wave >> 2, wn = wave & 3;
+  const int TM = M >> 8, TN = N >> 8;
+  const int ntiles = TM * TN;
   const int G = get_nblk();
   const int bid = get_bid();
-  const bool sup = (G == 512) && ((TN % SNN) == 0) && ((TM % SM) == 0);
-  const int SN = TN / SNN;
-  const int nunits = sup ? (TM / SM) * SN : TM * TN;
-  const int ustep = sup ? 8 : G;
-  const int slot8 = bid >> 3;
-  int u = sup ? (int)((bid + 8 - (rot & 7)) & 7) : (int)((bid + G - (rot % G)) % G);
-  rot += nunits;
-  if (u >= nunits) return;
+  const bool xmap = (G == 256);
+  int t0, tstep;
+  if (xmap) {
+    const int nun = (ntiles + 31) >> 5;
+    const int xs = (bid + 8 - (rot & 7)) & 7;
+    t0 = xs * 32 + (bid >> 3); tstep = 256;
+    rot += nun;
+  } else {
+    t0 = (bid + G - (rot % G)) % G; tstep = G;
+    rot += ntiles;
+  }
+  if (t0 >= ntiles) return;
   const int lrow = tid >> 2, lc = tid & 3;
   const int pc = (lc ^ ((tid >> 4) & 3)) * 8;
   const int nk = K >> 5;
   const int sw = (r >> 2) & 3;
   const int xo0 = ((0 + h) ^ sw) * 16, xo1 = ((2 + h) ^ sw) * 16;
-  const int aro = (wm * (BM / 2) + r) * 64, bro = BM * 64 + (wn * 64 + r) * 64;
-  auto tile_of = [&](int uu, int& m0, int& n0) {
-    if (sup) { const int sm = uu / SN, sn = uu - sm * SN; m0 = (sm * SM + (slot8 / SNN)) * BM; n0 = (sn * SNN + (slot8 % SNN)) << 7; }
-    else { const int mt = uu / TN; m0 = mt * BM; n0 = (uu - mt * TN) << 7; }
-  };
+  const int aro = (wm * 128 + r) * 64, bro = 16384 + (wn * 64 + r) * 64;
+  auto tile_of = [&](int t, int& m0, int& n0) { const int mt = t / TN; m0 = mt << 8; n0 = (t - mt * TN) << 8; };
   auto issue = [&](int m0, int n0, int ks, int slot) {
     const u16* ag = A + (size_t)(m0 + lrow) * lda + pc + ks * 32;
     const u16* bg = Bt + (size_t)(n0 + lrow) * ldb + pc + ks * 32;
     char* dst = smem + slot * STAGE + tid * 16;
 #pragma unroll
-    for (int i = 0; i < MI; i++)
-      __builtin_amdgcn_global_load_lds((const unsigned*)(ag + (size_t)i * 64 * lda), (__attribute__((address_space(3))) unsigned*)(dst + i * 4096), 16, 0, 0);
-#pragma unroll
     for (int i = 0; i < 2; i++)
-      __builtin_amdgcn_global_load_lds((const unsigned*)(bg + (size_t)i * 64 * ldb), (__attribute__((address_space(3))) unsigned*)(dst + BM * 64 + i * 4096), 16, 0, 0);
+      __builtin_amdgcn_global_load_lds((const unsigned*)(ag + (size_t)i * 128 * lda), (__attribute__((address_space(3))) unsigned*)(dst + i * 8192), 16, 0, 0);
+#pragma unroll
+    for (int i = 0; i < 2; i++)
+      __builtin_amdgcn_global_load_lds((const unsigned*)(bg + (size_t)i * 128 * ldb), (__attribute__((address_space(3))) unsigned*)(dst + 16384 + i * 8192), 16, 0, 0);
   };
-  int m0, n0;
-  tile_of(u, m0, n0);
-  int ui = u, ki = 0, mi0 = m0, ni0 = n0;
+  int t = t0, m0, n0;
+  tile_of(t, m0, n0);
+  int ti = t0, ki = 0, mi0 = m0, ni0 = n0;
   bool idone = false;
   int pend = 0;
   unsigned g = 0;
@@ -816,7 +819,7 @@
     if (!idone) {
       issue(mi0, ni0, ki, (g + pend) % NSLOT);
       pend++;
-      if (++ki == nk) { ki = 0; ui += ustep; if (ui < nunits) tile_of(ui, mi0, ni0); else idone = true; }
+      if (++ki == nk) { ki = 0; ti += tstep; if (ti < ntiles) tile_of(ti, mi0, ni0); else idone = true; }
     }
   }
   while (true) {
@@ -827,45 +830,50 @@
       for (int b = 0; b < 2; b++)
 #pragma unroll
         for (int i = 0; i < 16; i++) acc[a][b][i] = 0.f;
+    s16x8 a2[MI], b2, b3;
+    {
+      const s16x8 z = {0, 0, 0, 0, 0, 0, 0, 0};
+#pragma unroll
+      for (int i = 0; i < MI; i++) a2[i] = z;
+      b2 = z; b3 = z;
+    }
 #pragma unroll 1
     for (int kt = 0; kt < nk; kt++) {
-      if (DEPTH == 3) {
-        if (pend >= 3) asm volatile("s_waitcnt vmcnt(8)" ::: "memory");
-        else if (pend == 2) asm volatile("s_waitcnt vmcnt(4)" ::: "memory");
-        else asm volatile("s_waitcnt vmcnt(0)" ::: "memory");
-      } else {
-        asm volatile("s_waitcnt vmcnt(0)" ::: "memory");
-      }
+      if (pend >= 3) asm volatile("s_waitcnt vmcnt(%0)" ::"n"(2 * GPS) : "memory");
+      else if (pend == 2) asm volatile("s_waitcnt vmcnt(%0)" ::"n"(GPS) : "memory");
+      else asm volatile("s_waitcnt vmcnt(0)" ::: "memory");
       asm volatile("s_waitcnt lgkmcnt(0)" ::: "memory");
       __builtin_amdgcn_s_barrier();
-      if (DEPTH == 1) pend = 0;
       if (!idone) {
-        issue(mi0, ni0, ki, (g + (DEPTH == 1 ? 1 : pend)) % NSLOT);
-        if (DEPTH == 1) pend = 1;
-        if (++ki == nk) { ki = 0; ui += ustep; if (ui < nunits) tile_of(ui, mi0, ni0); else idone = true; }
+        issue(mi0, ni0, ki, (g + pend) % NSLOT);
+        if (++ki == nk) { ki = 0; ti += tstep; if (ti < ntiles) tile_of(ti, mi0, ni0); else idone = true; }
       } else {
-        if (DEPTH != 1) pend--;
+        pend--;
       }
       const char* sb = smem + (g % NSLOT) * STAGE;
       g++;
-      {
-        s16x8 a[MI], a2[MI];
-#pragma unroll
-        for (int i = 0; i < MI; i++) { a[i] = *(const s16x8*)(sb + aro + i * 32 * 64 + xo0); a2[i] = *(const s16x8*)(sb + aro + i * 32 * 64 + xo1); }
-        const s16x8 b0 = *(const s16x8*)(sb + bro + xo0);
-        const s16x8 b1 = *(const s16x8*)(sb + bro + 32 * 64 + xo0);
-        const s16x8 b2 = *(const s16x8*)(sb + bro + xo1);
-        const s16x8 b3 = *(const s16x8*)(sb + bro + 32 * 64 + xo1);
-#pragma unroll
-        for (int i = 0; i < MI; i++) { acc[i][0] = mfma(a[i], b0, acc[i][0]); acc[i][1] = mfma(a[i], b1, acc[i][1]); }
+      s16x8 a[MI];
+#pragma unroll
+      for (int i = 0; i < MI; i++) a[i] = *(const s16x8*)(sb + aro + i * 32 * 64 + xo0);
+      const s16x8 b0 = *(const s16x8*)(sb + bro + xo0);
+      const s16x8 b1 = *(const s16x8*)(sb + bro + 32 * 64 + xo0);
+      if (kt > 0) {
 #pragma unroll
         for (int i = 0; i < MI; i++) { acc[i][0] = mfma(a2[i], b2, acc[i][0]); acc[i][1] = mfma(a2[i], b3, acc[i][1]); }
       }
-    }
-    epilogue<EPI, MI>(P, l, acc, m0 + wm * (BM / 2), n0 + wn * 64, r, h);
-    u += ustep;
-    if (u >= nunits) break;
-    tile_of(u, m0, n0);
+#pragma unroll
+      for (int i = 0; i < MI; i++) a2[i] = *(const s16x8*)(sb + aro + i * 32 * 64 + xo1);
+      b2 = *(const s16x8*)(sb + bro + xo1);
+      b3 = *(const s16x8*)(sb + bro + 32 * 64 + xo1);
+#pragma unroll
+      for (int i = 0; i < MI; i++) { acc[i][0] = mfma(a[i], b0, acc[i][0]); acc[i][1] = mfma(a[i], b1, acc[i][1]); }
+    }
+#pragma unroll
+    for (int i = 0; i < MI; i++) { acc[i][0] = mfma(a2[i], b2, acc[i][0]); acc[i][1] = mfma(a2[i], b3, acc[i][1]); }
+    epilogue<EPI, MI>(P, l, acc, m0 + wm * 128, n0 + wn * 64, r, h);
+    t += tstep;
+    if (t >= ntiles) break;
+    tile_of(t, m0, n0);
   }
   asm volatile("s_waitcnt vmcnt(0) lgkmcnt(0)" ::: "memory");
 }
@@ -880,13 +888,13 @@
   const u16* krp = (const u16*)(P.ws + WS_KROPE);
   u16* mixed = (u16*)(P.ws + WS_ACTA);
   constexpr float LOG2E = 1.4426950408889634f;
-  const int total = 384 + 32 * 96;
+  const int total = 384 + 16 * 96;
   for (int t = get_bid(); t < total; t += get_nblk()) {
     bool isfox, issample; int b, hd, qb = 0;
     if (t < 256) { isfox = true; issample = true; b = t >> 3; hd = t & 7; }
     else if (t < 384) { isfox = false; issample = true; const int u = t - 256; b = u >> 2; hd = u & 3; }
     else {
-      const int u = t - 384; const int grp = u / 96; int w = u % 96; qb = 31 - grp; issample = false;
+      const int u = t - 384; const int grp = u / 96; int w = u % 96; qb = 15 - grp; issample = false;
       if (w < 32) { isfox = false; b = w >> 2; hd = w & 3; }
       else { w -= 32; isfox = true; b = w >> 3; hd = w & 7; }
     }
@@ -894,7 +902,7 @@
     J.wv = P.wv;
     size_t tok0, krow0;
     if (issample) { tok0 = (size_t)TP + (size_t)b * DS; krow0 = (size_t)TP + (size_t)b * SKS; J.nq = DS; J.Sk = SKS; J.qpos0 = PAST; }
-    else { tok0 = (size_t)b * SEQ + (size_t)qb * 128; krow0 = (size_t)b * SEQ; J.nq = 128; J.Sk = SEQ; J.qpos0 = qb * 128; }
+    else { tok0 = (size_t)b * SEQ + (size_t)qb * 256; krow0 = (size_t)b * SEQ; J.nq = 256; J.Sk = SEQ; J.qpos0 = qb * 256; }
     if (isfox) {
       J.Q = qf + tok0 * 512 + hd * 64; J.ldq = 512;
       J.K1 = fk + krow0 * 512 + hd * 64; J.ldk1 = 512; J.K2 = J.K1; J.ldk2 = 512;
@@ -924,13 +932,13 @@
   u16* xo = (u16*)(P.ws + WS_ACTA);
   constexpr float LOG2E = 1.4426950408889634f;
   const int nsamp = DB * 4 * 2;
-  const int total = nsamp + 256 * 4 * 2;
+  const int total = nsamp + 128 * 4 * 2;
   for (int t = get_bid(); t < total; t += get_nblk()) {
     AttnJob J;
     J.wv = P.wv;
     size_t tok0; int mb, hd, half;
     if (t < nsamp) { const int b = t >> 3; hd = (t >> 1) & 3; half = t & 1; tok0 = (size_t)TP + (size_t)b * DS; mb = NB + b; J.nq = DS; }
-    else { const int u = t - nsamp; const int qbk = u >> 3; hd = (u >> 1) & 3; half = u & 1; tok0 = (size_t)qbk * 128; mb = qbk >> 5; J.nq = 128; }
+    else { const int u = t - nsamp; const int qbk = u >> 3; hd = (u >> 1) & 3; half = u & 1; tok0 = (size_t)qbk * 256; mb = qbk >> 4; J.nq = 256; }
     J.Sk = NMEM; J.qpos0 = 0;
     J.Q = xq + tok0 * 1024 + hd * 256; J.ldq = 1024;
     J.K1 = mk + (size_t)mb * NMEM * 1024 + hd * 256; J.ldk1 = 1024; J.K2 = J.K1; J.ldk2 = 1024;
@@ -1006,32 +1014,32 @@
   switch (k) {
     case 0: phase_norm(P, P.in[10] + l * 1024, l); break;
     case 1:
-      gemm_phase<EPI_IN, BM_BIG>(P, l, actA, 1024, wt_ptr(P, l, WE_IN), 1024, 1024, TT, INP, smem, rot);
+      gemm_phase<EPI_IN>(P, l, actA, 1024, wt_ptr(P, l, WE_IN), 1024, 1024, TT, INP, smem, rot);
       if (l == 0) {
         for (int l2 = 0; l2 < NL; l2++)
-          gemm_phase<EPI_MEM, 128>(P, l2, (const u16*)(ws + WS_HMEM) + (size_t)l2 * NB * NMEM * 1024, 1024, wt_ptr(P, l2, WE_MKV), 1024, 1024,
+          gemm_phase<EPI_MEM>(P, l2, (const u16*)(ws + WS_HMEM) + (size_t)l2 * NB * NMEM * 1024, 1024, wt_ptr(P, l2, WE_MKV), 1024, 1024,
                               NB * NMEM, 2048, smem, rot);
       }
       break;
     case 2: phase_post(P, l, smem); break;
     case 3:
-      gemm_phase<EPI_KV, 128>(P, l, (const u16*)(ws + WS_CKV), 128, wt_ptr(P, l, WE_UKV), 128, 128, KROWS, 1024, smem, rot);
-      gemm_phase<EPI_UQ, 128>(P, l, (const u16*)(ws + WS_CQN), 256, wt_ptr(P, l, WE_UQ), 256, 256, TT, 768, smem, rot);
+      gemm_phase<EPI_KV>(P, l, (const u16*)(ws + WS_CKV), 128, wt_ptr(P, l, WE_UKV), 128, 128, KROWS, 1024, smem, rot);
+      gemm_phase<EPI_UQ>(P, l, (const u16*)(ws + WS_CQN), 256, wt_ptr(P, l, WE_UQ), 256, 256, TT, 768, smem, rot);
       break;
     case 4: phase_attn(P, l, smem); break;
-    case 5: if (dup) gemm_phase<EPI_RESID0, 128>(P, l, actA, 1024, wt_ptr(P, l, WE_OUT), 1024, 1024, TT, 1024, smem, rot); else gemm_phase<EPI_RESID, 128>(P, l, actA, 1024, wt_ptr(P, l, WE_OUT), 1024, 1024, TT, 1024, smem, rot); break;
+    case 5: if (dup) gemm_phase<EPI_RESID0>(P, l, actA, 1024, wt_ptr(P, l, WE_OUT), 1024, 1024, TT, 1024, smem, rot); else gemm_phase<EPI_RESID>(P, l, actA, 1024, wt_ptr(P, l, WE_OUT), 1024, 1024, TT, 1024, smem, rot); break;
     case 6: phase_norm(P, P.in[18] + l * 1024, -1); break;
-    case 7: gemm_phase<EPI_XQ, 128>(P, l, actA, 1024, wt_ptr(P, l, WE_XQ), 1024, 1024, TT, 1024, smem, rot); break;
+    case 7: gemm_phase<EPI_XQ>(P, l, actA, 1024, wt_ptr(P, l, WE_XQ), 1024, 1024, TT, 1024, smem, rot); break;
     case 8: phase_cross(P, l, smem); break;
-    case 9: if (dup) gemm_phase<EPI_RESID0, 128>(P, l, actA, 1024, wt_ptr(P, l, WE_XO), 1024, 1024, TT, 1024, smem, rot); else gemm_phase<EPI_RESID, 128>(P, l, actA, 1024, wt_ptr(P, l, WE_XO), 1024, 1024, TT, 1024, smem, rot); break;
+    case 9: if (dup) gemm_phase<EPI_RESID0>(P, l, actA, 1024, wt_ptr(P, l, WE_XO), 1024, 1024, TT, 1024, smem, rot); else gemm_phase<EPI_RESID>(P, l, actA, 1024, wt_ptr(P, l, WE_XO), 1024, 1024, TT, 1024, smem, rot); break;
     case 10: phase_norm(P, P.in[24] + l * 1024, -1); break;
-    case 11: gemm_phase<EPI_UP, BM_BIG>(P, l, actA, 1024, wt_ptr(P, l, WE_UP), 1024, 1024, TT, DFF, smem, rot); break;
-    case 12: if (dup) gemm_phase<EPI_RESID0, 128>(P, l, (const u16*)(ws + WS_R1 + R1_U), DFF, wt_ptr(P, l, WE_DN), DFF, DFF, TT, 1024, smem, rot); else gemm_phase<EPI_RESID, 128>(P, l, (const u16*)(ws + WS_R1 + R1_U), DFF, wt_ptr(P, l, WE_DN), DFF, DFF, TT, 1024, smem, rot); break;
-  }
-}
-
-__global__ void __launch_bounds__(256, LB_MIN) mega(Params P, int ph_lo, int ph_hi) {
-  __shared__ __attribute__((aligned(16))) char smem[SMEM_BYTES];
+    case 11: gemm_phase<EPI_UP>(P, l, actA, 1024, wt_ptr(P, l, WE_UP), 1024, 1024, TT, DFF, smem, rot); break;
+    case 12: if (dup) gemm_phase<EPI_RESID0>(P, l, (const u16*)(ws + WS_R1 + R1_U), DFF, wt_ptr(P, l, WE_DN), DFF, DFF, TT, 1024, smem, rot); else gemm_phase<EPI_RESID>(P, l, (const u16*)(ws + WS_R1 + R1_U), DFF, wt_ptr(P, l, WE_DN), DFF, DFF, TT, 1024, smem, rot); break;
+  }
+}
+
+__global__ void __launch_bounds__(NTHR) mega(Params P, int ph_lo, int ph_hi) {
+  extern __shared__ __attribute__((aligned(16))) char smem[];
   cg::grid_group grid = cg::this_grid();
   if (ph_hi > 4096) grid.sync();
   unsigned* bar = (unsigned*)(P.ws + WS_BAR);
@@ -1063,9 +1071,9 @@
     int dev = 0, cus = 0, per_cu = 0;
     hipGetDevice(&dev);
     hipDeviceGetAttribute(&cus, hipDeviceAttributeMultiprocessorCount, dev);
-    hipOccupancyMaxActiveBlocksPerMultiprocessor(&per_cu, mega, 256, 0);
-    if (per_cu < 1) per_cu = 1;
-    if (per_cu > 2) per_cu = 2;
+    hipFuncSetAttribute((const void*)mega, hipFuncAttributeMaxDynamicSharedMemorySize, SMEM_BYTES);
+    hipOccupancyMaxActiveBlocksPerMultiprocessor(&per_cu, mega, NTHR, SMEM_BYTES);
+    per_cu = 1;
     grid_blocks = cus * per_cu;
   }
   if (n_in != 28 || (size_t)out_size != O_END || ws_size < WS_END) {
@@ -1080,6 +1088,6 @@
   hipMemsetAsync((char*)d_ws + WS_BAR, 0, XCD_BAR_WORDS * 4, stream);
   int lo = 0, hi = NPHASE;
   void* args[] = {&p, &lo, &hi};
-  hipError_t e = hipLaunchCooperativeKernel((void*)mega, dim3(grid_blocks), dim3(256), args, 0, stream);
+  hipError_t e = hipLaunchCooperativeKernel((void*)mega, dim3(grid_blocks), dim3(NTHR), args, SMEM_BYTES, stream);
   if (e != hipSuccess) fprintf(stderr, "cooperative launch failed: %s (grid %d)\n", hipGetErrorString(e), grid_blocks);
 }
```

New measurement: 5.983 ms. 1.04x faster.
